# Performance work log

Hardware: AMD Instinct MI355X
Metric: run time of the kernel (lower is better)

The kernel has to match this reference:

```python
"""Hybrid bidirectional encoder trunk: DEPTH layers, each a single sandwich-normed
mixer sub-layer with parallel head groups (Hymba-style).

Per layer:
  h    = RMSNorm_pre(x)
  proj = h @ w_in   (one combined input projection; columns partitioned into
         A: q,k,v,gate | B: q,k,v,gate | C: c_q, c_kv, k_rope, gate)
  A: LongNet mixture of dilated sliding-window attentions, (window, dilation) in
     {(128,1),(512,4),(2048,16)}, keys gathered by stride (residue-class reshape),
     +-window/2 centred, ALiBi, the three patterns merged by softmax denominators
  B: windowed GQA (+-128 tokens) in banded 128-blocks with a learned per-head
     sink logit, ALiBi
  C: multi-head latent attention (low-rank q / kv, decoupled rotary key), full
     bidirectional, swept over 128-query blocks
  each branch output * SiLU(branch gate); concat over head groups -> w_o
  x    = x + RMSNorm_post(out)

Inputs:  x (BATCH, SEQ, D_MODEL) float32, positions (BATCH, SEQ) int32,
         per-layer weights stacked along a leading DEPTH axis.
Output:  (BATCH, SEQ, D_MODEL).
"""
import jax, jax.numpy as jnp
from jax import lax

D_MODEL = 1024
BATCH = 8
SEQ = 4096
DEPTH = 2

HEAD_DIM = 64
A_HEADS = 4
A_WIDTH = A_HEADS * HEAD_DIM
A_PATTERNS = ((128, 1), (512, 4), (2048, 16))
B_HEADS = 6
B_KV_HEADS = 2
B_GROUP = B_HEADS // B_KV_HEADS
B_WIDTH = B_HEADS * HEAD_DIM
B_KV_WIDTH = B_KV_HEADS * HEAD_DIM
B_WINDOW = 128
B_BLOCK = 128
C_HEADS = 6
C_NOPE = 64
C_ROPE = 32
C_V = 64
C_WIDTH = C_HEADS * C_V
Q_LORA = 256
KV_LORA = 128
ROPE_THETA = 10000.0
C_QBLOCK = 128
D_MIX = A_WIDTH + B_WIDTH + C_WIDTH
IN_SPLITS = (A_WIDTH, A_WIDTH, A_WIDTH, A_WIDTH,
             B_WIDTH, B_KV_WIDTH, B_KV_WIDTH, B_WIDTH,
             Q_LORA, KV_LORA, C_ROPE, C_WIDTH)
D_IN = 4 * A_WIDTH + 2 * B_WIDTH + 2 * B_KV_WIDTH + Q_LORA + KV_LORA + C_ROPE + C_WIDTH
N_ALIBI = A_HEADS + B_HEADS
RMS_EPS = 1e-6
NEG_INF = -1e30


def rmsnorm(x, g):
    xf = x.astype(jnp.float32)
    y = xf * lax.rsqrt(jnp.mean(xf * xf, axis=-1, keepdims=True) + RMS_EPS)
    return (y * g.astype(jnp.float32)).astype(x.dtype)


def split_cols(t, sizes):
    out, off = [], 0
    for s in sizes:
        out.append(t[..., off:off + s])
        off += s
    return out


def alibi_slopes():
    s = 2.0 ** (-8.0 * jnp.arange(1, N_ALIBI + 1, dtype=jnp.float32) / N_ALIBI)
    return s[B_HEADS:], s[:B_HEADS]


def rope(t, positions):
    half = C_ROPE // 2
    freq = ROPE_THETA ** (-2.0 * jnp.arange(half, dtype=jnp.float32) / C_ROPE)
    ang = positions.astype(jnp.float32)[..., None] * freq
    ang = ang.reshape(ang.shape[:2] + (1,) * (t.ndim - 3) + (half,))
    cos, sin = jnp.cos(ang), jnp.sin(ang)
    tf = t.astype(jnp.float32)
    t1, t2 = tf[..., :half], tf[..., half:]
    return jnp.concatenate([t1 * cos - t2 * sin, t1 * sin + t2 * cos], axis=-1).astype(t.dtype)


def banded_attention(q, k, v, half, blk, key_valid, dist_scale, slopes):
    """Centred local attention |i - j| <= half in banded blocks of size blk.
    q: (..., Hk, G, L, dh); k, v: (..., Hk, L, dh); key_valid broadcastable to (..., L);
    slopes: (Hk, G) ALiBi slopes, penalty -slope * |i - j| * dist_scale.
    Returns row max m, denominator l (..., Hk, G, L) and unnormalised sum acc (..., Hk, G, L, dh)."""
    *lead, hk, g, L, dh = q.shape
    nb = L // blk
    pad_kv = [(0, 0)] * (k.ndim - 2) + [(blk, blk), (0, 0)]
    kp = jnp.pad(k, pad_kv).reshape(k.shape[:-2] + (nb + 2, blk, dh))
    vp = jnp.pad(v, pad_kv).reshape(v.shape[:-2] + (nb + 2, blk, dh))
    kw = jnp.concatenate([kp[..., :-2, :, :], kp[..., 1:-1, :, :], kp[..., 2:, :, :]], axis=-2)
    vw = jnp.concatenate([vp[..., :-2, :, :], vp[..., 1:-1, :, :], vp[..., 2:, :, :]], axis=-2)
    valp = jnp.pad(key_valid, [(0, 0)] * (key_valid.ndim - 1) + [(blk, blk)], constant_values=False)
    valp = valp.reshape(key_valid.shape[:-1] + (nb + 2, blk))
    valw = jnp.concatenate([valp[..., :-2, :], valp[..., 1:-1, :], valp[..., 2:, :]], axis=-1)
    rel = jnp.arange(3 * blk)[None, :] - blk - jnp.arange(blk)[:, None]
    band = jnp.abs(rel) <= half
    bias = -slopes.astype(jnp.float32)[:, :, None, None, None] * (jnp.abs(rel) * dist_scale).astype(jnp.float32)
    qb = q.reshape(tuple(lead) + (hk, g, nb, blk, dh))
    s = jnp.einsum('...hgnqd,...hnkd->...hgnqk', qb, kw).astype(jnp.float32) * (dh ** -0.5) + bias
    mask = band & valw[..., None, None, :, None, :]
    s = jnp.where(mask, s, NEG_INF)
    m = jnp.max(s, axis=-1)
    p = jnp.exp(s - m[..., None])
    l = jnp.sum(p, axis=-1)
    acc = jnp.einsum('...hgnqk,...hnkd->...hgnqd', p, vw.astype(jnp.float32))
    shp = tuple(lead) + (hk, g, L)
    return m.reshape(shp), l.reshape(shp), acc.reshape(shp + (dh,))


def dilated_mixture(q, k, v, slopes_a):
    """q, k, v: (B, S, A_HEADS, dh). Each head attends, for every (window, dilation),
    to offsets 0, +-d, +-2d, ... up to +-window/2 (keys gathered by stride through the
    residue-class reshape t = j*d + r); the patterns are merged by softmax denominators."""
    B, S, H, dh = q.shape
    ms, ls, accs = [], [], []
    for window, d in A_PATTERNS:
        half = window // (2 * d)
        blk = half
        chunk = d * blk
        Sp = ((S + chunk - 1) // chunk) * chunk
        L = Sp // d

        def to_res(t):
            t = jnp.pad(t, [(0, 0), (0, Sp - S), (0, 0), (0, 0)])
            return t.reshape(B, L, d, H, dh).transpose(0, 2, 3, 1, 4)

        qr, kr, vr = to_res(q)[:, :, :, None], to_res(k), to_res(v)
        valid = (jnp.arange(L)[None, :] * d + jnp.arange(d)[:, None]) < S
        m, l, acc = banded_attention(qr, kr, vr, half, blk, valid, d, slopes_a[:, None])
        ms.append(m[:, :, :, 0].transpose(0, 3, 1, 2).reshape(B, Sp, H)[:, :S])
        ls.append(l[:, :, :, 0].transpose(0, 3, 1, 2).reshape(B, Sp, H)[:, :S])
        accs.append(acc[:, :, :, 0].transpose(0, 3, 1, 2, 4).reshape(B, Sp, H, dh)[:, :S])
    M = jnp.maximum(jnp.maximum(ms[0], ms[1]), ms[2])
    es = [jnp.exp(m - M) for m in ms]
    num = es[0][..., None] * accs[0] + es[1][..., None] * accs[1] + es[2][..., None] * accs[2]
    den = es[0] * ls[0] + es[1] * ls[1] + es[2] * ls[2]
    out = num / den[..., None]
    return out.reshape(B, S, H * dh).astype(q.dtype)


def windowed_gqa_sink(q, k, v, sink, slopes_b):
    """q: (B, S, B_HEADS, dh); k, v: (B, S, B_KV_HEADS, dh); sink: (B_HEADS,).
    Centred +-B_WINDOW window, ALiBi, sink logit added to each head's denominator."""
    B, S, _, dh = q.shape
    qg = q.reshape(B, S, B_KV_HEADS, B_GROUP, dh).transpose(0, 2, 3, 1, 4)
    kg = k.transpose(0, 2, 1, 3)
    vg = v.transpose(0, 2, 1, 3)
    valid = jnp.ones((S,), dtype=bool)
    m, l, acc = banded_attention(qg, kg, vg, B_WINDOW, B_BLOCK, valid, 1,
                                 slopes_b.reshape(B_KV_HEADS, B_GROUP))
    sk = sink.astype(jnp.float32).reshape(B_KV_HEADS, B_GROUP)[:, :, None]
    M = jnp.maximum(m, sk)
    e = jnp.exp(m - M)
    den = l * e + jnp.exp(sk - M)
    out = acc * (e / den)[..., None]
    return out.transpose(0, 3, 1, 2, 4).reshape(B, S, B_WIDTH).astype(q.dtype)


def mla(cq, ckv, kr, positions, q_norm_g, kv_norm_g, w_uq, w_ukv):
    """Multi-head latent attention, bidirectional. cq: (B,S,Q_LORA), ckv: (B,S,KV_LORA),
    kr: (B,S,C_ROPE) shared rotary key. Returns (B, S, C_WIDTH)."""
    B, S, _ = cq.shape
    q = (rmsnorm(cq, q_norm_g) @ w_uq).reshape(B, S, C_HEADS, C_NOPE + C_ROPE)
    q_nope = q[..., :C_NOPE]
    q_rope = rope(q[..., C_NOPE:], positions)
    kv = (rmsnorm(ckv, kv_norm_g) @ w_ukv).reshape(B, S, C_HEADS, C_NOPE + C_V)
    k_nope = kv[..., :C_NOPE]
    v32 = kv[..., C_NOPE:].astype(jnp.float32)
    k_rope = rope(kr, positions)
    nq = S // C_QBLOCK
    qn = q_nope.reshape(B, nq, C_QBLOCK, C_HEADS, C_NOPE).swapaxes(0, 1)
    qr = q_rope.reshape(B, nq, C_QBLOCK, C_HEADS, C_ROPE).swapaxes(0, 1)
    scale = (C_NOPE + C_ROPE) ** -0.5

    def block(args):
        qn_b, qr_b = args
        s = (jnp.einsum('bqhd,bkhd->bhqk', qn_b, k_nope)
             + jnp.einsum('bqhd,bkd->bhqk', qr_b, k_rope)).astype(jnp.float32) * scale
        p = jax.nn.softmax(s, axis=-1)
        return jnp.einsum('bhqk,bkhd->bqhd', p, v32)

    o = lax.map(block, (qn, qr))
    return o.swapaxes(0, 1).reshape(B, S, C_WIDTH).astype(cq.dtype)


def setup_inputs(seed: int = 0) -> dict:
    key = jax.random.key(seed)
    ks = jax.random.split(key, 13)
    f32 = jnp.float32
    x = jax.random.normal(ks[0], (BATCH, SEQ, D_MODEL), f32)
    offset = jax.random.randint(ks[1], (BATCH, 1), 0, 1024, dtype=jnp.int32)
    positions = (offset + jnp.arange(SEQ, dtype=jnp.int32)[None, :]).astype(jnp.int32)
    pre_norm = 1.0 + 0.02 * jax.random.normal(ks[2], (DEPTH, D_MODEL), f32)
    w_in = jax.random.normal(ks[3], (DEPTH, D_MODEL, D_IN), f32) * D_MODEL ** -0.5
    q_a_norm = 1.0 + 0.02 * jax.random.normal(ks[4], (DEPTH, Q_LORA), f32)
    kv_a_norm = 1.0 + 0.02 * jax.random.normal(ks[5], (DEPTH, KV_LORA), f32)
    w_uq = jax.random.normal(ks[6], (DEPTH, Q_LORA, C_HEADS * (C_NOPE + C_ROPE)), f32) * Q_LORA ** -0.5
    w_ukv = jax.random.normal(ks[7], (DEPTH, KV_LORA, C_HEADS * (C_NOPE + C_V)), f32) * KV_LORA ** -0.5
    sink = 0.5 * jax.random.normal(ks[8], (DEPTH, B_HEADS), f32)
    w_o = jax.random.normal(ks[9], (DEPTH, D_MIX, D_MODEL), f32) * D_MIX ** -0.5
    post_norm = 1.0 + 0.02 * jax.random.normal(ks[10], (DEPTH, D_MODEL), f32)
    return {"x": x, "positions": positions, "pre_norm": pre_norm, "w_in": w_in,
            "q_a_norm": q_a_norm, "kv_a_norm": kv_a_norm, "w_uq": w_uq, "w_ukv": w_ukv,
            "sink": sink, "w_o": w_o, "post_norm": post_norm}


def reference(x, positions, pre_norm, w_in, q_a_norm, kv_a_norm, w_uq, w_ukv, sink, w_o, post_norm):
    B, S, _ = x.shape
    slopes_a, slopes_b = alibi_slopes()
    for i in range(DEPTH):
        h = rmsnorm(x, pre_norm[i])
        proj = h @ w_in[i]
        (qa, ka, va, ga, qb, kb, vb, gb, cq, ckv, kr, gc) = split_cols(proj, IN_SPLITS)
        ya = dilated_mixture(qa.reshape(B, S, A_HEADS, HEAD_DIM), ka.reshape(B, S, A_HEADS, HEAD_DIM),
                             va.reshape(B, S, A_HEADS, HEAD_DIM), slopes_a) * jax.nn.silu(ga)
        yb = windowed_gqa_sink(qb.reshape(B, S, B_HEADS, HEAD_DIM), kb.reshape(B, S, B_KV_HEADS, HEAD_DIM),
                               vb.reshape(B, S, B_KV_HEADS, HEAD_DIM), sink[i], slopes_b) * jax.nn.silu(gb)
        yc = mla(cq, ckv, kr, positions, q_a_norm[i], kv_a_norm[i], w_uq[i], w_ukv[i]) * jax.nn.silu(gc)
        y = jnp.concatenate([ya, yb, yc], axis=-1) @ w_o[i]
        x = x + rmsnorm(y, post_norm[i])
    return x
```

## Files before the change

kernel.hip:

```cpp
#include <hip/hip_runtime.h>
#include <hip/hip_cooperative_groups.h>
#include <cstdint>
#include <cstdio>
#define WGM_GEMM1 4
#define WGM_OUT 4

constexpr int NBATCH = 8, SEQ = 4096, T = NBATCH * SEQ, DM = 1024, DIN = 2848, NP = 3072, DEPTH = 2;
constexpr int C_QA = 0, C_KA = 256, C_VA = 512, C_GA = 768, C_QB = 1024, C_KB = 1408, C_VB = 1536, C_GB = 1664,
              C_CQ = 2048, C_CKV = 2304, C_KR = 2432, C_GC = 2464;
constexpr int QC_LD = 576, KC_LD = 576, VC_LD = 384;
constexpr float LOG2E = 1.4426950408889634f;
constexpr float QS_AB = 0.125f * LOG2E;
constexpr float QS_C = 0.10206207261596575f * LOG2E;
constexpr float RMS_EPS = 1e-6f;

typedef unsigned short bf16_t;
typedef float f32x4 __attribute__((ext_vector_type(4)));
typedef unsigned u32x4 __attribute__((ext_vector_type(4)));
typedef unsigned u32x2 __attribute__((ext_vector_type(2)));

__device__ __forceinline__ int tid_opaque() { int t = threadIdx.x; asm volatile("" : "+v"(t)); return t; }
__device__ __forceinline__ float bf2f(bf16_t b) { return __uint_as_float((unsigned)b << 16); }
typedef float f32x2_t __attribute__((ext_vector_type(2))); typedef __bf16 bf16x2_t __attribute__((ext_vector_type(2)));
__device__ __forceinline__ unsigned pk2(float lo, float hi) { const f32x2_t v = {lo, hi}; const bf16x2_t b = __builtin_convertvector(v, bf16x2_t); return __builtin_bit_cast(unsigned, b); }
__device__ __forceinline__ unsigned f2bf(float f) { return pk2(f, 0.f) & 0xffffu; }
__device__ __forceinline__ float silu_f(float g) { return g * __builtin_amdgcn_rcpf(1.f + __builtin_amdgcn_exp2f(-g * LOG2E)); }
__device__ __forceinline__ int rope_perm(int r) { return r < 16 ? 2 * r : 2 * (r - 16) + 1; }
__device__ __forceinline__ float slope_all(int i) { return __builtin_amdgcn_exp2f(-0.8f * (float)(i + 1)); }

constexpr size_t MiB = 1u << 20;
constexpr size_t WS_CTL = 0;
constexpr size_t WS_WIN = 2 * MiB;
constexpr size_t WS_WUQ = 14 * MiB;
constexpr size_t WS_WUKV = 15 * MiB;
constexpr size_t WS_WO = 16 * MiB;
constexpr size_t WS_CS = 20 * MiB;
constexpr size_t WS_PARTQ = 24 * MiB;
constexpr size_t WS_PARTKV = 25 * MiB;
constexpr size_t WS_LSE1 = 26 * MiB;
constexpr size_t WS_LSE2 = 27 * MiB;
constexpr size_t WS_RINV = 28 * MiB;
constexpr size_t WS_XB = 32 * MiB;
constexpr size_t WS_PROJ = 96 * MiB;
constexpr size_t WS_QC = 288 * MiB;
constexpr size_t WS_KC = 324 * MiB;
constexpr size_t WS_VC = 360 * MiB;
constexpr size_t WS_OA1 = 384 * MiB;
constexpr size_t WS_OA2 = 400 * MiB;
constexpr size_t WS_YMIX = 416 * MiB;
constexpr size_t WS_Y = 96 * MiB;
constexpr size_t WS_END = 480 * MiB;

struct Params {
    const float* x; const int* pos; const float* pre_norm; const float* w_in; const float* q_norm; const float* kv_norm;
    const float* w_uq; const float* w_ukv; const float* sink; const float* w_o; const float* post_norm;
    float* out; unsigned char* ws;
};

template <int KIND, int NTH>
__device__ __forceinline__ void prep_tile(const float* W, const float* g, bf16_t* WT, int K, int N, int ldk, int tile, float* lds) {
    const int tid = threadIdx.x, ntn = (N + 63) / 64, kt = tile / ntn, nt = tile % ntn, k0 = kt * 64, n0 = nt * 64;
    constexpr int RPI = NTH / 64;
    for (int i = 0; i < 64 / RPI; ++i) { const int kk = i * RPI + (tid >> 6), nn = tid & 63, n = n0 + nn;
        float v = 0.f; if (n < N) v = W[(size_t)(k0 + kk) * N + n] * (g ? g[k0 + kk] : 1.f);
        lds[kk * 65 + nn] = v; }
    __syncthreads();
    for (int i = 0; i < 64 / RPI; ++i) { const int nn = i * RPI + (tid >> 6), kk = tid & 63, n = n0 + nn;
        if (n < N) { int dst = n; float sc = 1.f;
            if (KIND == 0) { if (n < 256 || (n >= C_QB && n < C_KB)) sc = QS_AB; if (n >= C_KR && n < C_GC) dst = C_KR + rope_perm(n - C_KR); }
            if (KIND == 1) { sc = QS_C; const int h = n / 96, w = n % 96; dst = h * 96 + (w < 64 ? w : 64 + rope_perm(w - 64)); }
            if (KIND == 2) { const int h = n / 128, w = n % 128; dst = (w < 64) ? h * 64 + w : 384 + h * 64 + (w - 64); }
            WT[(size_t)dst * ldk + k0 + kk] = (bf16_t)f2bf(lds[kk * 65 + nn] * sc); } }
    __syncthreads();
}
constexpr int TL_IN = 16 * 45, TL_UQ = 4 * 9, TL_UKV = 2 * 12, TL_O = 16 * 16, TL_LAYER = TL_IN + TL_UQ + TL_UKV + TL_O;
template <int NTH>
__device__ __forceinline__ void prologue_weights(const Params& p, float* lds, int bid, int nblk) {
    for (int it = bid; it < DEPTH * TL_LAYER; it += nblk) {
        const int l = it / TL_LAYER; int r = it % TL_LAYER;
        bf16_t* win = (bf16_t*)(p.ws + WS_WIN) + (size_t)l * NP * DM; bf16_t* wuq = (bf16_t*)(p.ws + WS_WUQ) + (size_t)l * 768 * 256;
        bf16_t* wukv = (bf16_t*)(p.ws + WS_WUKV) + (size_t)l * 768 * 256; bf16_t* wo = (bf16_t*)(p.ws + WS_WO) + (size_t)l * DM * DM;
        if (r < TL_IN) { prep_tile<0, NTH>(p.w_in + (size_t)l * DM * DIN, p.pre_norm + l * DM, win, DM, DIN, DM, r, lds); continue; } r -= TL_IN;
        if (r < TL_UQ) { prep_tile<1, NTH>(p.w_uq + (size_t)l * 256 * 576, p.q_norm + l * 256, wuq, 256, 576, 256, r, lds); continue; } r -= TL_UQ;
        if (r < TL_UKV) { prep_tile<2, NTH>(p.w_ukv + (size_t)l * 128 * 768, p.kv_norm + l * 128, wukv, 128, 768, 256, r, lds); continue; } r -= TL_UKV;
        prep_tile<3, NTH>(p.w_o + (size_t)l * DM * DM, nullptr, wo, DM, DM, DM, r, lds);
    }
    const int gt = bid * NTH + threadIdx.x, ng = nblk * NTH;
    for (int l = 0; l < DEPTH; ++l) {
        unsigned* a = (unsigned*)((bf16_t*)(p.ws + WS_WIN) + (size_t)l * NP * DM + (size_t)DIN * DM);
        for (int i = gt; i < (NP - DIN) * DM / 2; i += ng) a[i] = 0u;
        unsigned* b = (unsigned*)((bf16_t*)(p.ws + WS_WUQ) + (size_t)l * 768 * 256 + (size_t)576 * 256);
        for (int i = gt; i < 192 * 256 / 2; i += ng) b[i] = 0u;
        unsigned* c = (unsigned*)((bf16_t*)(p.ws + WS_WUKV) + (size_t)l * 768 * 256);
        for (int i = gt; i < 768 * 64; i += ng) { const int row = i / 64, cw = i % 64; c[row * 128 + 64 + cw] = 0u; }
    }
}
__device__ __forceinline__ void prologue_rope(const Params& p, int gt, int ng) {
    float2* cs = (float2*)(p.ws + WS_CS);
    for (int i = gt; i < T * 16; i += ng) { const int t = i >> 4, f = i & 15;
        const float freq = __builtin_amdgcn_exp2f(-(float)f * (13.287712379549449f / 16.f));
        const float ang = (float)p.pos[t] * freq;
        double rev = (double)ang * 0.15915494309189535; rev -= __builtin_rint(rev);
        const float rv = (float)rev;
        cs[i] = make_float2(__builtin_amdgcn_cosf(rv), __builtin_amdgcn_sinf(rv)); }
}
__device__ __forceinline__ float wave_sum(float v) {
#pragma unroll
    for (int o = 1; o < 64; o <<= 1) v += __shfl_xor(v, o);
    return v;
}
template <int MODE>
__device__ __forceinline__ void row_pass(const float* x, const bf16_t* xbin, const bf16_t* y, const float* g, float* out, bf16_t* xb, float* rinv, int gw, int ngw, int lane) {
    constexpr int R = 2;
    for (int m0 = gw; m0 < T; m0 += R * ngw) {
        f32x4 v[R][4], w[R][4]; float ri[R];
#pragma unroll
        for (int rr = 0; rr < R; ++rr) { const int m = m0 + rr * ngw; if (m < T) {
            if (MODE >= 1) { const u32x2* xr = (const u32x2*)(xbin + (size_t)m * DM) + lane; ri[rr] = rinv[m];
#pragma unroll
                for (int j = 0; j < 4; ++j) { const u32x2 xx = xr[64 * j]; v[rr][j] = (f32x4){__uint_as_float(xx.x << 16), __uint_as_float(xx.x & 0xffff0000u), __uint_as_float(xx.y << 16), __uint_as_float(xx.y & 0xffff0000u)}; } }
            else { const f32x4* xr = (const f32x4*)(x + (size_t)m * DM) + lane;
#pragma unroll
                for (int j = 0; j < 4; ++j) v[rr][j] = xr[64 * j]; }
            if (MODE >= 1) { const u32x2* yr = (const u32x2*)(y + (size_t)m * DM) + lane;
#pragma unroll
                for (int j = 0; j < 4; ++j) { const u32x2 yy = yr[64 * j]; w[rr][j] = (f32x4){__uint_as_float(yy.x << 16), __uint_as_float(yy.x & 0xffff0000u), __uint_as_float(yy.y << 16), __uint_as_float(yy.y & 0xffff0000u)}; } } } }
#pragma unroll
        for (int rr = 0; rr < R; ++rr) { const int m = m0 + rr * ngw; if (m < T) {
            if (MODE >= 1) {
#pragma unroll
                for (int j = 0; j < 4; ++j) v[rr][j] = v[rr][j] * ri[rr]; }
            if (MODE >= 1) { float s = 0.f;
#pragma unroll
                for (int j = 0; j < 4; ++j) s += (w[rr][j].x * w[rr][j].x + w[rr][j].y * w[rr][j].y) + (w[rr][j].z * w[rr][j].z + w[rr][j].w * w[rr][j].w);
                const float rs = 1.f / sqrtf(wave_sum(s) * (1.f / DM) + RMS_EPS);
#pragma unroll
                for (int j = 0; j < 4; ++j) { const f32x4 gg = ((const f32x4*)g)[lane + 64 * j]; v[rr][j] = v[rr][j] + w[rr][j] * rs * gg; if (MODE == 2) ((f32x4*)(out + (size_t)m * DM))[lane + 64 * j] = v[rr][j]; } }
            if (MODE <= 1) { float s = 0.f;
#pragma unroll
                for (int j = 0; j < 4; ++j) s += (v[rr][j].x * v[rr][j].x + v[rr][j].y * v[rr][j].y) + (v[rr][j].z * v[rr][j].z + v[rr][j].w * v[rr][j].w);
                const float ms = sqrtf(wave_sum(s) * (1.f / DM) + RMS_EPS), rs = 1.f / ms;
                if (lane == 0) rinv[m] = ms;
                u32x2* o8 = (u32x2*)(xb + (size_t)m * DM) + lane;
#pragma unroll
                for (int j = 0; j < 4; ++j) { u32x2 o; o.x = pk2(v[rr][j].x * rs, v[rr][j].y * rs); o.y = pk2(v[rr][j].z * rs, v[rr][j].w * rs); o8[64 * j] = o; } } } }
    }
}
__device__ __forceinline__ void kr_rope_pass(const Params& p, int gt, int ng) {
    const bf16_t* proj = (const bf16_t*)(p.ws + WS_PROJ); bf16_t* kc = (bf16_t*)(p.ws + WS_KC); const float2* cs = (const float2*)(p.ws + WS_CS);
    for (int i = gt; i < T * 16; i += ng) { const int t = i >> 4, f = i & 15;
        const unsigned w = *(const unsigned*)(proj + (size_t)t * NP + C_KR + 2 * f);
        const float t1 = bf2f((bf16_t)(w & 0xffffu)), t2 = bf2f((bf16_t)(w >> 16)); const float2 c = cs[i];
        const unsigned o = pk2(t1 * c.x - t2 * c.y, t1 * c.y + t2 * c.x);
#pragma unroll
        for (int h = 0; h < 6; ++h) *(unsigned*)(kc + (size_t)t * KC_LD + h * 96 + 64 + 2 * f) = o; }
}

struct EpProj { bf16_t* O;
    __device__ __forceinline__ void apply8(int row, int col, const float* v) const {
        if (col >= DIN) return;
        u32x4 w; w.x = pk2(v[0], v[1]); w.y = pk2(v[2], v[3]); w.z = pk2(v[4], v[5]); w.w = pk2(v[6], v[7]); *(u32x4*)(O + (size_t)row * NP + col) = w; } };
struct EpQ { bf16_t* O; const float* part;
    __device__ __forceinline__ float rowscale(int row) const { const f32x4 pp = *(const f32x4*)(part + (size_t)row * 4); return 1.f / sqrtf(((pp.x + pp.y) + (pp.z + pp.w)) * (1.f / 256.f) + RMS_EPS); }
    __device__ __forceinline__ void apply8s(int row, int col, const float* v, float rs) const {
        if (col >= 576) return;
        u32x4 w; w.x = pk2(v[0] * rs, v[1] * rs); w.y = pk2(v[2] * rs, v[3] * rs); w.z = pk2(v[4] * rs, v[5] * rs); w.w = pk2(v[6] * rs, v[7] * rs); *(u32x4*)(O + (size_t)row * QC_LD + col) = w; } };
struct EpKV { bf16_t* Kc; bf16_t* Vc; const float* part;
    __device__ __forceinline__ float rowscale(int row) const { const f32x4 pp = *(const f32x4*)(part + (size_t)row * 4); return 1.f / sqrtf(((pp.x + pp.y) + (pp.z + pp.w)) * (1.f / 128.f) + RMS_EPS); }
    __device__ __forceinline__ void apply8s(int row, int col, const float* v, float rs) const {
        u32x4 w; w.x = pk2(v[0] * rs, v[1] * rs); w.y = pk2(v[2] * rs, v[3] * rs); w.z = pk2(v[4] * rs, v[5] * rs); w.w = pk2(v[6] * rs, v[7] * rs);
        if (col < 384) { const int h = col >> 6; *(u32x4*)(Kc + (size_t)row * KC_LD + h * 96 + (col & 63)) = w; }
        else *(u32x4*)(Vc + (size_t)row * VC_LD + (col - 384)) = w; } };
struct EpY { bf16_t* O;
    __device__ __forceinline__ void apply8(int row, int col, const float* v) const {
        u32x4 w; w.x = pk2(v[0], v[1]); w.y = pk2(v[2], v[3]); w.z = pk2(v[4], v[5]); w.w = pk2(v[6], v[7]); *(u32x4*)(O + (size_t)row * DM + col) = w; } };
struct EpF32 { float* O;
    __device__ __forceinline__ void apply8(int row, int col, const float* v) const {
        f32x4* o = (f32x4*)(O + (size_t)row * DM + col); o[0] = (f32x4){v[0], v[1], v[2], v[3]}; o[1] = (f32x4){v[4], v[5], v[6], v[7]}; } };


namespace pg8 {
#define PG8_LAS __attribute__((address_space(3)))
typedef short bf16x8 __attribute__((ext_vector_type(8)));
constexpr int BM = 256, BK = 64, HALF = 128, HTB = HALF * BK * 2  , STAGE_BYTES = 8 * HTB, NXCD = 8, WGM = 4;
__host__ __device__ __forceinline__ int lds_byte(int r, int c) { const int st = (r >> 4) * 2 + (c >> 5), rr = r & 15, cc = c & 31, ob = rr * 64 + cc * 2; return st * 1024 + (ob ^ (((ob >> 9) & 1) << 5)); }
__host__ __device__ __forceinline__ void stage_rc(int b, int& R, int& C) { const int st = b / 1024, sb = b % 1024, swz = sb ^ (((sb >> 9) & 1) << 5); R = (st >> 1) * 16 + swz / 64; C = (st & 1) * 32 + (swz % 64) / 2; }
__host__ __device__ __forceinline__ int perm32(int rho) { const int n = rho >> 4, i = rho & 15; return 8 * (i >> 2) + 4 * n + (i & 3); }
struct Unit { int pm, pn; };
struct Gemm { const bf16_t* A; const bf16_t* Bt; int lda, ldb, K; };
struct StaticOrder {
    int nM, nN, nwg, G, c, wgm;
    __host__ __device__ void init(int M, int N, int G_, int c_, int wgm_ = WGM) { nM = M / BM; nN = N / BM; nwg = nM * nN; G = G_; c = c_; wgm = wgm_; }
    __host__ __device__ bool next(int i, Unit& u) const {
        const long L = (long)i * G + c; if (L >= nwg) return false;
        int wgid = (int)L; { const int q = nwg / NXCD, r = nwg % NXCD, xcd = wgid % NXCD, off = wgid / NXCD; wgid = (xcd < r ? xcd * (q + 1) : r * (q + 1) + (xcd - r) * q) + off; }
        const int nig = wgm * nN, gid = wgid / nig, fm = gid * wgm, gsz = (nM - fm) < wgm ? (nM - fm) : wgm;
        u.pm = fm + ((wgid % nig) % gsz); u.pn = (wgid % nig) / gsz; return true;
    }
    __device__ __forceinline__ void a_ready(const Unit&) const {}
    __device__ __forceinline__ void done(const Unit&) const {}
};
struct RangeOrder {
    int lo, cnt, nN, G, c, i0;
    __device__ void init(int lo_, int cnt_, int nN_, int G_, int c_) { lo = lo_; cnt = cnt_; nN = nN_; G = G_; c = c_; i0 = (c >= lo) ? 0 : (lo - c + G - 1) / G; }
    __device__ bool next(int i, Unit& u) const { const int Lg = (i0 + i) * G + c - lo; if (Lg >= cnt) return false; u.pm = Lg / nN; u.pn = Lg % nN; return true; }
    __device__ __forceinline__ void a_ready(const Unit&) const {}
    __device__ __forceinline__ void done(const Unit&) const {}
};
template <class E8, bool SSQ, bool ROWSCALE = false> struct EpiWrap {
    static constexpr bool PERM = true, AFTER_DRAIN = false;
    E8 e; float* partq; float* partkv;
    __device__ __forceinline__ void operator()(const f32x4 (&acc)[2][2][4][2], const Unit& u, int wr, int wc, int fr, int fq) const {
        const int row0 = u.pm * BM + wr * 64 + fr, col0 = u.pn * BM + wc * 32 + 8 * fq;
        float rsc[2][4];
        if constexpr (ROWSCALE) {
#pragma unroll
            for (int ai = 0; ai < 2; ++ai)
#pragma unroll
                for (int m = 0; m < 4; ++m) rsc[ai][m] = e.rowscale(row0 + ai * HALF + m * 16); }
#pragma unroll
        for (int ai = 0; ai < 2; ++ai)
#pragma unroll
            for (int m = 0; m < 4; ++m) { const int row = row0 + ai * HALF + m * 16;
#pragma unroll
                for (int bj = 0; bj < 2; ++bj) { const f32x4 a = acc[ai][bj][m][0], b = acc[ai][bj][m][1]; const float v[8] = {a[0], a[1], a[2], a[3], b[0], b[1], b[2], b[3]};
                    if constexpr (ROWSCALE) e.apply8s(row, col0 + bj * HALF, v, rsc[ai][m]); else e.apply8(row, col0 + bj * HALF, v); }
                }
        if (SSQ && (u.pn == C_CQ / 256 || u.pn == C_CKV / 256)) { const bool isq = (u.pn == C_CQ / 256); float* part = isq ? partq : partkv;
#pragma unroll
            for (int ai = 0; ai < 2; ++ai)
#pragma unroll
                for (int m = 0; m < 4; ++m) { float s = 0.f;
#pragma unroll
                    for (int n = 0; n < 2; ++n) { const f32x4 a = acc[ai][0][m][n]; s += (a[0] * a[0] + a[1] * a[1]) + (a[2] * a[2] + a[3] * a[3]); }
                    if (isq) {
#pragma unroll
                        for (int n = 0; n < 2; ++n) { const f32x4 a = acc[ai][1][m][n]; s += (a[0] * a[0] + a[1] * a[1]) + (a[2] * a[2] + a[3] * a[3]); } }
                    s += __shfl_xor(s, 16); s += __shfl_xor(s, 32);
                    if (fq == 0) part[(size_t)(row0 + ai * HALF + m * 16) * 4 + wc] = s; } }
    }
};
template <class Epi, class Sched, bool ALIGN_EPI = false, bool SP2 = false>
__device__ __forceinline__ void gemm_phase(PG8_LAS unsigned char* lds, const Gemm g, const Sched& S, const Epi& E) {
    const int tid = tid_opaque(), wid = __builtin_amdgcn_readfirstlane(tid >> 6), lane = tid & 63, wr = wid >> 2, wc = wid & 3, fr = lane & 15, fq = lane >> 4;
    const int K = g.K, nt = K / BK, lda = g.lda, ldb = g.ldb;
    unsigned voffA[2], voffB[2];
#pragma unroll
    for (int i = 0; i < 2; ++i) { int R, C; stage_rc(tid * 16 + i * 8192, R, C); const int Rb = Epi::PERM ? ((R & ~31) + perm32(R & 31)) : R;
        voffA[i] = (unsigned)(R * lda + C) * 2u; voffB[i] = (unsigned)(Rb * ldb + C) * 2u; }
    const size_t kstep = (size_t)(BK * 2);
    const size_t hsA = (size_t)HALF * lda * 2, hsB = (size_t)HALF * ldb * 2;
    const size_t tsA = 2 * hsA, tsB = 2 * hsB;
    const unsigned ldsw = (unsigned)wid * 1024u;
    const int aoff = lds_byte(wr * 64 + fr, fq * 8), boff = lds_byte(wc * 32 + fr, fq * 8);
#define PG8_SA(b, h) (((b) * 2 + (h)) * HTB)
#define PG8_SB(b, h) ((4 + (b) * 2 + (h)) * HTB)
#define PG8_STAGE(bufoff, gbase, voff) do { _Pragma("unroll") for (int _i = 0; _i < 2; ++_i) \
        __builtin_amdgcn_global_load_lds((const unsigned*)((const char*)(gbase) + (voff)[_i]), (PG8_LAS unsigned*)(lds + (bufoff) + ldsw + _i * 8192), 16, 0, 0); } while (0)
#define PG8_LDA(dst, b, h) do { _Pragma("unroll") for (int m = 0; m < 4; ++m) _Pragma("unroll") for (int k = 0; k < 2; ++k) dst[m][k] = *(const PG8_LAS bf16x8*)(lds + PG8_SA(b, h) + aoff + m * 2048 + k * 1024); } while (0)
#define PG8_LDB(dst, b, h) do { _Pragma("unroll") for (int n = 0; n < 2; ++n) _Pragma("unroll") for (int k = 0; k < 2; ++k) dst[n][k] = *(const PG8_LAS bf16x8*)(lds + PG8_SB(b, h) + boff + n * 2048 + k * 1024); } while (0)
#define PG8_MMA(ai, bj, At, Bt) do { __builtin_amdgcn_s_setprio(1); _Pragma("unroll") for (int m = 0; m < 4; ++m) _Pragma("unroll") for (int n = 0; n < 2; ++n) _Pragma("unroll") for (int k = 0; k < 2; ++k) \
        acc[ai][bj][m][n] = __builtin_amdgcn_mfma_f32_16x16x32_bf16(Bt[n][k], At[m][k], acc[ai][bj][m][n], 0, 0, 0); __builtin_amdgcn_s_setprio(0); } while (0)
#define PG8_WAIT_V(n) asm volatile("s_waitcnt vmcnt(" #n ")" ::: "memory")
#define PG8_WAIT_L(n) asm volatile("s_waitcnt lgkmcnt(" #n ")" ::: "memory")
#define PG8_BAR __builtin_amdgcn_s_barrier()
#define PG8_SCHED __builtin_amdgcn_sched_barrier(0)
    Unit cur, nxt; int ui = 0;
    if (!S.next(0, cur)) return;
    f32x4 acc[2][2][4][2];
#pragma unroll
    for (int a = 0; a < 2; ++a)
#pragma unroll
        for (int b = 0; b < 2; ++b)
#pragma unroll
            for (int m = 0; m < 4; ++m)
#pragma unroll
                for (int n = 0; n < 2; ++n) acc[a][b][m][n] = (f32x4){0.f, 0.f, 0.f, 0.f};
    bf16x8 At[4][2], B0[2][2], B1[2][2];
    const char* cA = (const char*)g.A + (size_t)cur.pm * tsA; const char* cB = (const char*)g.Bt + (size_t)cur.pn * tsB;
    S.a_ready(cur);
    if constexpr (SP2) {
        PG8_STAGE(PG8_SB(0, 0), cB, voffB); PG8_STAGE(PG8_SB(0, 1), cB + hsB, voffB); PG8_STAGE(PG8_SA(0, 0), cA, voffA); PG8_STAGE(PG8_SA(0, 1), cA + hsA, voffA);
        if (wr == 1) PG8_BAR;
        PG8_WAIT_V(2); PG8_BAR;
        PG8_STAGE(PG8_SB(1, 0), cB + kstep, voffB); PG8_STAGE(PG8_SA(1, 0), cA + kstep, voffA); PG8_STAGE(PG8_SB(1, 1), cB + hsB + kstep, voffB);
        PG8_WAIT_V(6); PG8_BAR;
    } else {
        PG8_STAGE(PG8_SB(0, 0), cB, voffB); PG8_STAGE(PG8_SA(0, 0), cA, voffA); PG8_STAGE(PG8_SB(0, 1), cB + hsB, voffB); PG8_STAGE(PG8_SA(0, 1), cA + hsA, voffA);
        if (wr == 1) PG8_BAR;
        PG8_WAIT_V(4); PG8_BAR;
        PG8_STAGE(PG8_SB(1, 0), cB + kstep, voffB); PG8_STAGE(PG8_SA(1, 0), cA + kstep, voffA); PG8_STAGE(PG8_SB(1, 1), cB + hsB + kstep, voffB);
        PG8_WAIT_V(6); PG8_BAR;
    }
    for (;;) {
        const bool has_next = S.next(ui + 1, nxt);
        const char* nA = has_next ? (const char*)g.A + (size_t)nxt.pm * tsA : cA; const char* nB = has_next ? (const char*)g.Bt + (size_t)nxt.pn * tsB : cB;
#pragma unroll 1
        for (int t = 0; t < nt; t += 2) {
            const bool last = (t == nt - 2);
            const char* a1 = cA + (size_t)(t + 1) * kstep;
            const char* a2 = last ? nA : cA + (size_t)(t + 2) * kstep; const char* b2 = last ? nB : cB + (size_t)(t + 2) * kstep;
            const char* a3 = a2 + kstep; const char* b3 = b2 + kstep;
            if (last && has_next) S.a_ready(nxt);
            if constexpr (SP2) {
            PG8_LDB(B0, 0, 0); PG8_LDB(B1, 0, 1); PG8_SCHED; PG8_LDA(At, 0, 0); PG8_STAGE(PG8_SA(1, 1), a1 + hsA, voffA);
            PG8_WAIT_V(8); PG8_WAIT_L(0); PG8_BAR; PG8_MMA(0, 0, At, B0); PG8_MMA(0, 1, At, B1); PG8_BAR; PG8_SCHED;
            PG8_LDA(At, 0, 1); PG8_STAGE(PG8_SB(0, 0), b2, voffB); PG8_STAGE(PG8_SB(0, 1), b2 + hsB, voffB); PG8_STAGE(PG8_SA(0, 0), a2, voffA);
            PG8_WAIT_V(8); PG8_WAIT_L(0); PG8_BAR; PG8_MMA(1, 0, At, B0); PG8_MMA(1, 1, At, B1); PG8_BAR; PG8_SCHED;
            PG8_LDB(B0, 1, 0); PG8_LDB(B1, 1, 1); PG8_SCHED; PG8_LDA(At, 1, 0); PG8_STAGE(PG8_SA(0, 1), a2 + hsA, voffA);
            PG8_WAIT_V(8); PG8_WAIT_L(0); PG8_BAR; PG8_MMA(0, 0, At, B0); PG8_MMA(0, 1, At, B1); PG8_BAR; PG8_SCHED;
            PG8_LDA(At, 1, 1); PG8_STAGE(PG8_SB(1, 0), b3, voffB); PG8_STAGE(PG8_SB(1, 1), b3 + hsB, voffB); PG8_STAGE(PG8_SA(1, 0), a3, voffA);
            PG8_WAIT_V(8); PG8_WAIT_L(0); PG8_BAR; PG8_MMA(1, 0, At, B0); PG8_MMA(1, 1, At, B1); PG8_BAR; PG8_SCHED;
            } else {
            PG8_LDB(B0, 0, 0); PG8_SCHED; PG8_LDA(At, 0, 0); PG8_STAGE(PG8_SA(1, 1), a1 + hsA, voffA);
            PG8_WAIT_L(8); PG8_BAR; PG8_WAIT_L(0); PG8_MMA(0, 0, At, B0); PG8_BAR; PG8_SCHED;
            PG8_LDB(B1, 0, 1); PG8_STAGE(PG8_SB(0, 0), b2, voffB);
            PG8_BAR; PG8_WAIT_L(0); PG8_MMA(0, 1, At, B1); PG8_BAR;
            PG8_LDA(At, 0, 1); PG8_STAGE(PG8_SA(0, 0), a2, voffA);
            PG8_BAR; PG8_WAIT_L(0); PG8_MMA(1, 0, At, B0); PG8_BAR; PG8_SCHED;
            PG8_STAGE(PG8_SB(0, 1), b2 + hsB, voffB);
            PG8_WAIT_V(6); PG8_BAR; PG8_MMA(1, 1, At, B1); PG8_BAR;
            PG8_LDB(B0, 1, 0); PG8_SCHED; PG8_LDA(At, 1, 0); PG8_STAGE(PG8_SA(0, 1), a2 + hsA, voffA);
            PG8_WAIT_L(8); PG8_BAR; PG8_WAIT_L(0); PG8_MMA(0, 0, At, B0); PG8_BAR; PG8_SCHED;
            PG8_LDB(B1, 1, 1); PG8_STAGE(PG8_SB(1, 0), b3, voffB);
            PG8_BAR; PG8_WAIT_L(0); PG8_MMA(0, 1, At, B1); PG8_BAR;
            PG8_LDA(At, 1, 1); PG8_STAGE(PG8_SA(1, 0), a3, voffA);
            PG8_BAR; PG8_WAIT_L(0); PG8_MMA(1, 0, At, B0); PG8_BAR; PG8_SCHED;
            PG8_STAGE(PG8_SB(1, 1), b3 + hsB, voffB);
            PG8_WAIT_V(6); PG8_BAR; PG8_MMA(1, 1, At, B1); PG8_BAR;
            }
        }
        if constexpr (ALIGN_EPI) { if (wr == 0) PG8_BAR; }
        if constexpr (!Epi::AFTER_DRAIN) { E(acc, cur, wr, wc, fr, fq); S.done(cur); }
        if (!has_next) break;
#pragma unroll
        for (int a = 0; a < 2; ++a)
#pragma unroll
            for (int b = 0; b < 2; ++b)
#pragma unroll
                for (int m = 0; m < 4; ++m)
#pragma unroll
                    for (int n = 0; n < 2; ++n) acc[a][b][m][n] = (f32x4){0.f, 0.f, 0.f, 0.f};
        cur = nxt; cA = nA; cB = nB; ++ui;
        if constexpr (ALIGN_EPI) { if (wr == 1) PG8_BAR; }
    }
    PG8_WAIT_V(0);
    if constexpr (!ALIGN_EPI) { if (wr == 0) PG8_BAR; }
    PG8_BAR;
    if constexpr (Epi::AFTER_DRAIN) { E.fused(acc, cur, wr, wc, fr, fq, lds, wid, lane); S.done(cur); }
#undef PG8_SA
#undef PG8_SB
#undef PG8_STAGE
#undef PG8_LDA
#undef PG8_LDB
#undef PG8_MMA
#undef PG8_WAIT_V
#undef PG8_WAIT_L
#undef PG8_BAR
#undef PG8_SCHED
}
}

namespace att {
typedef short bf16x8 __attribute__((ext_vector_type(8)));
typedef short s16x4 __attribute__((ext_vector_type(4)));
typedef float f32x16 __attribute__((ext_vector_type(16)));
#define ALAS __attribute__((address_space(3)))
#define SBAR() __builtin_amdgcn_sched_barrier(0)
constexpr float THR2 = 11.5f;
constexpr int KP64 = 144, KP96 = 208, VTB = 8192;
__device__ __forceinline__ int crow(int r, int hi) { return (r & 3) + 8 * (r >> 2) + 4 * hi; }
__device__ __forceinline__ unsigned cvtpk(float lo, float hi) { unsigned r; asm volatile("v_cvt_pk_bf16_f32 %0, %1, %2" : "=v"(r) : "v"(lo), "v"(hi)); return r; }
__device__ __forceinline__ int v_st(int k, int c) { const int kk = (k & ~0xC) | ((k & 4) << 1) | ((k & 8) >> 1); return ((kk >> 3) * 2 + (c >> 5)) * 512 + ((kk & 7) * 32 + (c & 31)) * 2; }
__device__ __forceinline__ int v_rd_base(int lane) { return ((lane & 3) << 3) | (((lane >> 2) & 3) << 6) | (((lane >> 4) & 1) << 5) | (((lane >> 5) & 1) << 8); }
constexpr int v_rd_off(int d0, int ks, int half) { return d0 * 512 + ks * 2048 + half * 1024; }
typedef short v4i16_t __attribute__((ext_vector_type(4)));
template <int OFF> __device__ __forceinline__ s16x4 tr_read(int vb) {
    return __builtin_bit_cast(s16x4, __builtin_amdgcn_ds_read_tr16_b64_v4i16((ALAS v4i16_t*)(uintptr_t)(unsigned)(vb + OFF))); }
template <int D0> __device__ __forceinline__ void pv_one(f32x16& od, int vb, bf16x8 pa0, bf16x8 pa1, bf16x8 pa2, bf16x8 pa3) {
    const s16x4 l0 = tr_read<v_rd_off(D0, 0, 0)>(vb), h0 = tr_read<v_rd_off(D0, 0, 1)>(vb), l1 = tr_read<v_rd_off(D0, 1, 0)>(vb), h1 = tr_read<v_rd_off(D0, 1, 1)>(vb);
    const s16x4 l2 = tr_read<v_rd_off(D0, 2, 0)>(vb), h2 = tr_read<v_rd_off(D0, 2, 1)>(vb), l3 = tr_read<v_rd_off(D0, 3, 0)>(vb), h3 = tr_read<v_rd_off(D0, 3, 1)>(vb);
#define ATT_PK(L, H) (bf16x8){L[0], L[1], L[2], L[3], H[0], H[1], H[2], H[3]}
    od = __builtin_amdgcn_mfma_f32_32x32x16_bf16(pa0, ATT_PK(l0, h0), od, 0, 0, 0);
    od = __builtin_amdgcn_mfma_f32_32x32x16_bf16(pa1, ATT_PK(l1, h1), od, 0, 0, 0);
    od = __builtin_amdgcn_mfma_f32_32x32x16_bf16(pa2, ATT_PK(l2, h2), od, 0, 0, 0);
    od = __builtin_amdgcn_mfma_f32_32x32x16_bf16(pa3, ATT_PK(l3, h3), od, 0, 0, 0);
#undef ATT_PK
}
__device__ __forceinline__ void pv2(f32x16* o, int vb, bf16x8 pa0, bf16x8 pa1, bf16x8 pa2, bf16x8 pa3) { pv_one<0>(o[0], vb, pa0, pa1, pa2, pa3); pv_one<1>(o[1], vb, pa0, pa1, pa2, pa3); }
template <int NK, int PITCH> __device__ __forceinline__ void qkt(f32x16& p0, f32x16& p1, const ALAS unsigned char* Ks, const bf16x8* qr, int r32, int hi) {
    p0 = f32x16{}; p1 = f32x16{};
#pragma unroll
    for (int d0 = 0; d0 < NK; ++d0) { const int cb = (d0 * 16 + hi * 8) * 2;
        const bf16x8 b0 = *(const ALAS bf16x8*)(Ks + r32 * PITCH + cb);
        const bf16x8 b1 = *(const ALAS bf16x8*)(Ks + (32 + r32) * PITCH + cb);
        p0 = __builtin_amdgcn_mfma_f32_32x32x16_bf16(b0, qr[d0], p0, 0, 0, 0);
        p1 = __builtin_amdgcn_mfma_f32_32x32x16_bf16(b1, qr[d0], p1, 0, 0, 0); }
}
__device__ __forceinline__ void partialSM(f32x16& p0, f32x16& p1, float& m_reg, float& alpha) {
    float pmax = p0[0];
#pragma unroll
    for (int r = 1; r < 16; ++r) pmax = fmaxf(pmax, p0[r]);
#pragma unroll
    for (int r = 0; r < 16; ++r) pmax = fmaxf(pmax, p1[r]);
    { auto rr = __builtin_amdgcn_permlane32_swap(__float_as_uint(pmax), __float_as_uint(pmax), false, false); pmax = fmaxf(__uint_as_float(rr[0]), __uint_as_float(rr[1])); }
    float mn;
    if (__builtin_expect(__all(pmax - m_reg <= THR2), 1)) { mn = m_reg; alpha = 1.f; }
    else { mn = fmaxf(m_reg, pmax); alpha = __builtin_amdgcn_exp2f(m_reg - mn); m_reg = mn; }
#pragma unroll
    for (int r = 0; r < 16; ++r) { p0[r] -= mn; p1[r] -= mn; }
#pragma unroll
    for (int r = 0; r < 16; ++r) p0[r] = __builtin_amdgcn_exp2f(p0[r]);
}
template <int NK, int PITCH> __device__ __forceinline__ void qkt_neg(f32x16& p0, f32x16& p1, const ALAS unsigned char* Ks, const bf16x8* qr, const f32x16& negm, int r32, int hi) {
#pragma unroll
    for (int d0 = 0; d0 < NK; ++d0) { const int cb = (d0 * 16 + hi * 8) * 2;
        const bf16x8 b0 = *(const ALAS bf16x8*)(Ks + r32 * PITCH + cb);
        const bf16x8 b1 = *(const ALAS bf16x8*)(Ks + (32 + r32) * PITCH + cb);
        if (d0 == 0) { p0 = __builtin_amdgcn_mfma_f32_32x32x16_bf16(b0, qr[0], negm, 0, 0, 0); p1 = __builtin_amdgcn_mfma_f32_32x32x16_bf16(b1, qr[0], negm, 0, 0, 0); }
        else { p0 = __builtin_amdgcn_mfma_f32_32x32x16_bf16(b0, qr[d0], p0, 0, 0, 0); p1 = __builtin_amdgcn_mfma_f32_32x32x16_bf16(b1, qr[d0], p1, 0, 0, 0); } }
}
__device__ __forceinline__ float rowmax32(const f32x16& p0, const f32x16& p1) {
    float pmax = p0[0];
#pragma unroll
    for (int r = 1; r < 16; ++r) pmax = fmaxf(pmax, p0[r]);
#pragma unroll
    for (int r = 0; r < 16; ++r) pmax = fmaxf(pmax, p1[r]);
    auto rr = __builtin_amdgcn_permlane32_swap(__float_as_uint(pmax), __float_as_uint(pmax), false, false); return fmaxf(__uint_as_float(rr[0]), __uint_as_float(rr[1]));
}
__device__ __forceinline__ void partialSM_first(f32x16& p0, f32x16& p1, float& m_reg, f32x16& negm, float& alpha) {
    const float pmax = rowmax32(p0, p1); m_reg = pmax; alpha = 0.f;
#pragma unroll
    for (int r = 0; r < 16; ++r) { p0[r] -= pmax; p1[r] -= pmax; negm[r] = -pmax; }
    asm volatile("" : "+v"(negm));
#pragma unroll
    for (int r = 0; r < 16; ++r) p0[r] = __builtin_amdgcn_exp2f(p0[r]);
}
__device__ __forceinline__ void partialSM_rel(f32x16& p0, f32x16& p1, float& m_reg, f32x16& negm, float& alpha) {
    const float pmax = rowmax32(p0, p1);
    if (__builtin_expect(__all(pmax <= THR2), 1)) { alpha = 1.f; }
    else { const float dl = fmaxf(pmax, 0.f); m_reg += dl; alpha = __builtin_amdgcn_exp2f(-dl);
#pragma unroll
        for (int r = 0; r < 16; ++r) { p0[r] -= dl; p1[r] -= dl; negm[r] = -m_reg; }
        asm volatile("" : "+v"(negm)); }
#pragma unroll
    for (int r = 0; r < 16; ++r) p0[r] = __builtin_amdgcn_exp2f(p0[r]);
}
__device__ __forceinline__ void finishSM(f32x16& p0, f32x16& p1, float alpha, float& l_reg, bf16x8& pa0, bf16x8& pa1, bf16x8& pa2, bf16x8& pa3) {
#pragma unroll
    for (int r = 0; r < 16; ++r) p1[r] = __builtin_amdgcn_exp2f(p1[r]);
    float ps = 0.f;
#pragma unroll
    for (int r = 0; r < 16; ++r) ps += p0[r];
#pragma unroll
    for (int r = 0; r < 16; ++r) ps += p1[r];
    { auto rr = __builtin_amdgcn_permlane32_swap(__float_as_uint(ps), __float_as_uint(ps), false, false); ps = __uint_as_float(rr[0]) + __uint_as_float(rr[1]); }
    l_reg = l_reg * alpha + ps;
#define ATT_PK4(P, BASE, OUT) do { unsigned a0 = cvtpk(P[BASE + 0], P[BASE + 1]), a1 = cvtpk(P[BASE + 2], P[BASE + 3]); \
    unsigned b0 = cvtpk(P[BASE + 4], P[BASE + 5]), b1 = cvtpk(P[BASE + 6], P[BASE + 7]); \
    auto r0 = __builtin_amdgcn_permlane32_swap(a0, b0, false, false); auto r1 = __builtin_amdgcn_permlane32_swap(a1, b1, false, false); \
    u32x4 w = {r0[0], r1[0], r0[1], r1[1]}; OUT = __builtin_bit_cast(bf16x8, w); } while (0)
    ATT_PK4(p0, 0, pa0); ATT_PK4(p0, 8, pa1); ATT_PK4(p1, 0, pa2); ATT_PK4(p1, 8, pa3);
#undef ATT_PK4
}
#define ATT_RESC(a, al_l) do { if (__any((a) < 1.f)) { if (hi == 0) (al_l)[r32] = (a); asm volatile("s_waitcnt lgkmcnt(0)" ::: "memory"); \
    _Pragma("unroll") for (int d_ = 0; d_ < 2; ++d_) _Pragma("unroll") for (int r_ = 0; r_ < 16; ++r_) o[d_][r_] *= (al_l)[crow(r_, hi)]; } } while (0)
__device__ __forceinline__ void unpack8(const u32x4 w, float* f) {
#pragma unroll
    for (int j = 0; j < 4; ++j) { f[2 * j] = __uint_as_float(w[j] << 16); f[2 * j + 1] = __uint_as_float(w[j] & 0xffff0000u); }
}
__device__ __forceinline__ u32x4 pack8(const float* f) { u32x4 w; w.x = pk2(f[0], f[1]); w.y = pk2(f[2], f[3]); w.z = pk2(f[4], f[5]); w.w = pk2(f[6], f[7]); return w; }

__device__ __forceinline__ int cv_st(int k, int sc) { return (sc >> 2) * 4096 + k * 64 + (sc & 3) * 16; }
__device__ __forceinline__ int cv_rd_base(int lane) { return ((lane >> 4) & 1) * 32 + (lane & 3) * 8 + (4 * (lane >> 5) + ((lane & 15) >> 2)) * 64; }
__device__ __forceinline__ bf16x8 c_frag_rt(int vb, int d0, int ks) { const s16x4 l = tr_read<0>(vb + d0 * 4096 + ks * 1024), h = tr_read<512>(vb + d0 * 4096 + ks * 1024); return (bf16x8){l[0], l[1], l[2], l[3], h[0], h[1], h[2], h[3]}; }
__device__ __forceinline__ void finishSM_pack(f32x16& p0, f32x16& p1, float alpha, float& l_reg, bf16x8 (&pa)[4]) {
#pragma unroll
    for (int r = 0; r < 16; ++r) p1[r] = __builtin_amdgcn_exp2f(p1[r]);
    float ps = 0.f;
#pragma unroll
    for (int r = 0; r < 16; ++r) ps += p0[r];
#pragma unroll
    for (int r = 0; r < 16; ++r) ps += p1[r];
    { auto rr = __builtin_amdgcn_permlane32_swap(__float_as_uint(ps), __float_as_uint(ps), false, false); ps = __uint_as_float(rr[0]) + __uint_as_float(rr[1]); }
    l_reg = l_reg * alpha + ps;
    { u32x4 w = {cvtpk(p0[0], p0[1]), cvtpk(p0[2], p0[3]), cvtpk(p0[4], p0[5]), cvtpk(p0[6], p0[7])}; pa[0] = __builtin_bit_cast(bf16x8, w); }
    { u32x4 w = {cvtpk(p0[8], p0[9]), cvtpk(p0[10], p0[11]), cvtpk(p0[12], p0[13]), cvtpk(p0[14], p0[15])}; pa[1] = __builtin_bit_cast(bf16x8, w); }
    { u32x4 w = {cvtpk(p1[0], p1[1]), cvtpk(p1[2], p1[3]), cvtpk(p1[4], p1[5]), cvtpk(p1[6], p1[7])}; pa[2] = __builtin_bit_cast(bf16x8, w); }
    { u32x4 w = {cvtpk(p1[8], p1[9]), cvtpk(p1[10], p1[11]), cvtpk(p1[12], p1[13]), cvtpk(p1[14], p1[15])}; pa[3] = __builtin_bit_cast(bf16x8, w); }
}
template <int I> __device__ __forceinline__ bf16x8 c_frag(int vb, const ALAS unsigned char* Kb) {
    if constexpr (I < 8) { constexpr int d0 = I & 1, ks = I >> 1; const s16x4 l = tr_read<d0 * 4096 + ks * 1024>(vb), h = tr_read<d0 * 4096 + ks * 1024 + 512>(vb); return (bf16x8){l[0], l[1], l[2], l[3], h[0], h[1], h[2], h[3]}; }
    else { constexpr int d0 = (I - 8) >> 1, half = (I - 8) & 1; return *(const ALAS bf16x8*)(Kb + half * 32 * KP96 + d0 * 32); }
}
template <int I> struct CMSeg {
    static __device__ __forceinline__ void run(f32x16* o, f32x16& p0, f32x16& p1, bf16x8 (&F)[4], const bf16x8 (&pa)[4], const bf16x8* qr, const f32x16& negm, int vb, const ALAS unsigned char* Kb) {
        if constexpr (I < 8) { o[I & 1] = __builtin_amdgcn_mfma_f32_32x32x16_bf16(pa[I >> 1], F[I & 3], o[I & 1], 0, 0, 0); }
        else { constexpr int d0 = (I - 8) >> 1, half = (I - 8) & 1;
            if constexpr (half == 0) { if constexpr (d0 == 0) p0 = __builtin_amdgcn_mfma_f32_32x32x16_bf16(F[I & 3], qr[0], negm, 0, 0, 0); else p0 = __builtin_amdgcn_mfma_f32_32x32x16_bf16(F[I & 3], qr[d0], p0, 0, 0, 0); }
            else { if constexpr (d0 == 0) p1 = __builtin_amdgcn_mfma_f32_32x32x16_bf16(F[I & 3], qr[0], negm, 0, 0, 0); else p1 = __builtin_amdgcn_mfma_f32_32x32x16_bf16(F[I & 3], qr[d0], p1, 0, 0, 0); } }
        if constexpr (I + 4 < 20) F[I & 3] = c_frag<I + 4>(vb, Kb);
        SBAR();
        if constexpr (I + 1 < 20) CMSeg<I + 1>::run(o, p0, p1, F, pa, qr, negm, vb, Kb);
    }
};
__device__ __forceinline__ void c_mseg(f32x16* o, f32x16& p0, f32x16& p1, const bf16x8 (&pa)[4], const bf16x8* qr, const f32x16& negm, int vb, const ALAS unsigned char* Kb) {
    bf16x8 F[4]; SBAR();
    F[0] = c_frag<0>(vb, Kb); F[1] = c_frag<1>(vb, Kb); F[2] = c_frag<2>(vb, Kb); F[3] = c_frag<3>(vb, Kb); SBAR();
    CMSeg<0>::run(o, p0, p1, F, pa, qr, negm, vb, Kb);
}

constexpr int C2_KB = 128 * KP96, C2_VB = 2 * VTB, C_LDS_K = 0, C_LDS_V = 2 * C2_KB, C_LDS_WS = C_LDS_V + 3 * C2_VB, C_LDS_STG = C_LDS_WS + 8 * 256, C_LDS_END = C_LDS_STG + 8 * 4096;
template <int F> __device__ __forceinline__ bf16x8 c2_frag(int vb, const ALAS unsigned char* Kb) {
    if constexpr (F < 16) { constexpr int sub = F >> 3, f = F & 7, d0 = f & 1, ks = f >> 1; const s16x4 l = tr_read<sub * VTB + d0 * 4096 + ks * 1024>(vb), h = tr_read<sub * VTB + d0 * 4096 + ks * 1024 + 512>(vb);
        return (bf16x8){l[0], l[1], l[2], l[3], h[0], h[1], h[2], h[3]}; }
    else { constexpr int f = F - 16, sub = f / 12, g = f % 12, d0 = g >> 1, half = g & 1; return *(const ALAS bf16x8*)(Kb + (sub * 64 + half * 32) * KP96 + d0 * 32); }
}
template <int I> struct C2MSeg {
    static __device__ __forceinline__ void run(f32x16* o, f32x16 (&p)[4], bf16x8 (&F)[4], const bf16x8 (&pa)[8], const bf16x8* qr, const f32x16& negm, int vb, const ALAS unsigned char* Kb) {
        if constexpr (I < 16) { constexpr int sub = I >> 3, f = I & 7; o[f & 1] = __builtin_amdgcn_mfma_f32_32x32x16_bf16(pa[sub * 4 + (f >> 1)], F[I & 3], o[f & 1], 0, 0, 0); }
        else { constexpr int f = I - 16, sub = f / 12, g = f % 12, d0 = g >> 1, half = g & 1, idx = sub * 2 + half;
            if constexpr (d0 == 0) p[idx] = __builtin_amdgcn_mfma_f32_32x32x16_bf16(F[I & 3], qr[0], negm, 0, 0, 0); else p[idx] = __builtin_amdgcn_mfma_f32_32x32x16_bf16(F[I & 3], qr[d0], p[idx], 0, 0, 0); }
        if constexpr (I + 4 < 40) F[I & 3] = c2_frag<I + 4>(vb, Kb);
        SBAR();
        if constexpr (I + 1 < 40) C2MSeg<I + 1>::run(o, p, F, pa, qr, negm, vb, Kb);
    }
};
__device__ __forceinline__ void c2_mseg(f32x16* o, f32x16 (&p)[4], const bf16x8 (&pa)[8], const bf16x8* qr, const f32x16& negm, int vb, const ALAS unsigned char* Kb) {
    bf16x8 F[4]; SBAR();
    F[0] = c2_frag<0>(vb, Kb); F[1] = c2_frag<1>(vb, Kb); F[2] = c2_frag<2>(vb, Kb); F[3] = c2_frag<3>(vb, Kb); SBAR();
    C2MSeg<0>::run(o, p, F, pa, qr, negm, vb, Kb);
}
__device__ __forceinline__ float rowmax64(const f32x16 (&p)[4]) {
    float pmax = p[0][0];
#pragma unroll
    for (int i = 0; i < 4; ++i)
#pragma unroll
        for (int r = 0; r < 16; ++r) pmax = fmaxf(pmax, p[i][r]);
    auto rr = __builtin_amdgcn_permlane32_swap(__float_as_uint(pmax), __float_as_uint(pmax), false, false); return fmaxf(__uint_as_float(rr[0]), __uint_as_float(rr[1]));
}
__device__ __forceinline__ void partialSM4_first(f32x16 (&p)[4], float& m_reg, f32x16& negm, float& alpha) {
    const float pmax = rowmax64(p); m_reg = pmax; alpha = 0.f;
#pragma unroll
    for (int i = 0; i < 4; ++i)
#pragma unroll
        for (int r = 0; r < 16; ++r) p[i][r] -= pmax;
#pragma unroll
    for (int r = 0; r < 16; ++r) negm[r] = -pmax;
    asm volatile("" : "+v"(negm));
}
__device__ __forceinline__ void partialSM4_rel(f32x16 (&p)[4], float& m_reg, f32x16& negm, float& alpha) {
    const float pmax = rowmax64(p);
    if (__builtin_expect(__all(pmax <= THR2), 1)) { alpha = 1.f; }
    else { const float dl = fmaxf(pmax, 0.f); m_reg += dl; alpha = __builtin_amdgcn_exp2f(-dl);
#pragma unroll
        for (int i = 0; i < 4; ++i)
#pragma unroll
            for (int r = 0; r < 16; ++r) p[i][r] -= dl;
#pragma unroll
        for (int r = 0; r < 16; ++r) negm[r] = -m_reg;
        asm volatile("" : "+v"(negm)); }
}
__device__ __forceinline__ void finishSM4_pack(f32x16 (&p)[4], float alpha, float& l_reg, bf16x8 (&pa)[8]) {
    float ps = 0.f;
#pragma unroll
    for (int i = 0; i < 4; ++i)
#pragma unroll
        for (int r = 0; r < 16; ++r) { p[i][r] = __builtin_amdgcn_exp2f(p[i][r]); ps += p[i][r]; }
    { auto rr = __builtin_amdgcn_permlane32_swap(__float_as_uint(ps), __float_as_uint(ps), false, false); ps = __uint_as_float(rr[0]) + __uint_as_float(rr[1]); }
    l_reg = l_reg * alpha + ps;
#pragma unroll
    for (int i = 0; i < 4; ++i) {
        { u32x4 w = {cvtpk(p[i][0], p[i][1]), cvtpk(p[i][2], p[i][3]), cvtpk(p[i][4], p[i][5]), cvtpk(p[i][6], p[i][7])}; pa[2 * i] = __builtin_bit_cast(bf16x8, w); }
        { u32x4 w = {cvtpk(p[i][8], p[i][9]), cvtpk(p[i][10], p[i][11]), cvtpk(p[i][12], p[i][13]), cvtpk(p[i][14], p[i][15])}; pa[2 * i + 1] = __builtin_bit_cast(bf16x8, w); } }
}
enum { BK_A_PART = 0, BK_A_MERGE = 1, BK_B = 2 };
template <int KIND> __device__ __forceinline__ void band_prefetch(const Params& p, bf16x8 (&sk)[8], bf16x8 (&sv)[8], int tid);
__device__ __forceinline__ void attn_c_run(const Params& p, int u0, int G, ALAS unsigned char* lds, bf16x8 (&bsk)[8], bf16x8 (&bsv)[8]) {
    const int tid = tid_opaque(), wid = __builtin_amdgcn_readfirstlane(tid >> 6), lane = tid & 63, r32 = lane & 31, hi = lane >> 5;
    if (u0 >= 768) return;
    const bf16_t* qc = (const bf16_t*)(p.ws + WS_QC);
    ALAS unsigned char* K_lds = lds + C_LDS_K; ALAS unsigned char* V_lds = lds + C_LDS_V;
    ALAS float* wsf = (ALAS float*)(lds + C_LDS_WS) + wid * 64; ALAS float* li_l = wsf; ALAS float* al_l = wsf + 32;
    ALAS bf16_t* stg = (ALAS bf16_t*)(lds + C_LDS_STG) + wid * 2048;
    const int sr = tid >> 3, sc = tid & 7, sr2 = tid >> 2, sc2 = 8 + (tid & 3);
    const int kdst = sr * KP96 + sc * 16, kdst2 = sr2 * KP96 + sc2 * 16, vdst = cv_st(sr, sc);
    const int vb0 = (int)(uintptr_t)V_lds + cv_rd_base(lane);
    const ALAS unsigned char* Kb0 = K_lds + r32 * KP96 + hi * 16;
    bf16x8 skA, skB, skR, svA, svB, qr[6];
#define C_UNIT_PTRS(U, KS_, KS2_, VS_, QROW_) do { const int b_ = (U) / 96, h_ = ((U) >> 4) % 6, qb_ = (U) & 15; \
        const bf16_t* kc_ = (const bf16_t*)(p.ws + WS_KC) + (size_t)b_ * SEQ * KC_LD + h_ * 96; const bf16_t* vc_ = (const bf16_t*)(p.ws + WS_VC) + (size_t)b_ * SEQ * VC_LD + h_ * 64; \
        KS_ = kc_ + (size_t)sr * KC_LD + sc * 8; KS2_ = kc_ + (size_t)sr2 * KC_LD + sc2 * 8; VS_ = vc_ + (size_t)sr * VC_LD + sc * 8; QROW_ = (size_t)b_ * SEQ + qb_ * 256 + wid * 32; } while (0)
#define C_SLOAD(t) do { skA = *(const bf16x8*)(ksrc + (size_t)(t) * 128 * KC_LD); skB = *(const bf16x8*)(ksrc + ((size_t)(t) * 128 + 64) * KC_LD); skR = *(const bf16x8*)(ksrc2 + (size_t)(t) * 128 * KC_LD); \
        svA = *(const bf16x8*)(vsrc + (size_t)(t) * 128 * VC_LD); svB = *(const bf16x8*)(vsrc + ((size_t)(t) * 128 + 64) * VC_LD); } while (0)
    const bf16_t* ksrc; const bf16_t* ksrc2; const bf16_t* vsrc; size_t qrow0; int u = u0;
    C_UNIT_PTRS(u, ksrc, ksrc2, vsrc, qrow0);
    C_SLOAD(0);
#pragma unroll
    for (int d0 = 0; d0 < 6; ++d0) qr[d0] = *(const bf16x8*)(qc + (qrow0 + r32) * QC_LD + ((u >> 4) % 6) * 96 + d0 * 16 + hi * 8);
  for (;;) {
    const int h = (u >> 4) % 6;
    float m_reg = 0.f, l_reg = 0.f; f32x16 o[2]; o[0] = f32x16{}; o[1] = f32x16{}; f32x16 negm = f32x16{};
    { const float2* cs = (const float2*)(p.ws + WS_CS) + (qrow0 + r32) * 16;
#pragma unroll
      for (int d0 = 4; d0 < 6; ++d0) { float f[8]; unpack8(__builtin_bit_cast(u32x4, qr[d0]), f);
#pragma unroll
          for (int j = 0; j < 4; ++j) { const float2 c = cs[8 * (d0 - 4) + 4 * hi + j]; const float t1 = f[2 * j], t2 = f[2 * j + 1]; f[2 * j] = t1 * c.x - t2 * c.y; f[2 * j + 1] = t1 * c.y + t2 * c.x; }
          qr[d0] = __builtin_bit_cast(bf16x8, pack8(f)); } }
#define C_SWRITE(ks, vs) do { *(ALAS bf16x8*)(K_lds + (ks) * C2_KB + kdst) = skA; *(ALAS bf16x8*)(K_lds + (ks) * C2_KB + 64 * KP96 + kdst) = skB; *(ALAS bf16x8*)(K_lds + (ks) * C2_KB + kdst2) = skR; \
        *(ALAS bf16x8*)(V_lds + (vs) * C2_VB + vdst) = svA; *(ALAS bf16x8*)(V_lds + (vs) * C2_VB + VTB + vdst) = svB; } while (0)
#define C_HBAR() do { SBAR(); asm volatile("s_waitcnt lgkmcnt(0)" ::: "memory"); __builtin_amdgcn_s_barrier(); asm volatile("" ::: "memory"); SBAR(); } while (0)
    f32x16 pp[4]; float alpha; bf16x8 pa[8]; constexpr int NT = SEQ / 128; const bool lag = wid >= 4;
    int v_prev = 2, v_cur = 0, v_next = 1;
#define C_VROT() do { const int t_ = v_prev; v_prev = v_cur; v_cur = v_next; v_next = t_; } while (0)
#define C_STAGE(T, KSN) do { if ((T) + 1 < NT) { C_SWRITE(KSN, v_next); if ((T) + 2 < NT) C_SLOAD((T) + 2); } } while (0)
#define C_STEP(T, KS) do { \
        C_STAGE(T, 1 - (KS)); \
        c2_mseg(o, pp, pa, qr, negm, vb0 + v_prev * C2_VB, Kb0 + (KS) * C2_KB); \
        C_HBAR(); \
        partialSM4_rel(pp, m_reg, negm, alpha); ATT_RESC(alpha, al_l); finishSM4_pack(pp, alpha, l_reg, pa); \
        C_HBAR(); C_VROT(); } while (0)
    C_SWRITE(0, 0); C_SLOAD(1); __syncthreads();
    if (lag) C_HBAR();
    C_STAGE(0, 1);
    { qkt<6, KP96>(pp[0], pp[1], K_lds, qr, r32, hi); qkt<6, KP96>(pp[2], pp[3], K_lds + 64 * KP96, qr, r32, hi); }
    C_HBAR();
    partialSM4_first(pp, m_reg, negm, alpha); finishSM4_pack(pp, alpha, l_reg, pa);
    C_HBAR(); C_VROT();
    for (int t = 1; t + 1 < NT; t += 2) { C_STEP(t, 1); C_STEP(t + 1, 0); }
    const int un = u + G; const bf16_t* nks; const bf16_t* nks2; const bf16_t* nvs; size_t nqrow = 0;
    if (un < 768) { C_UNIT_PTRS(un, nks, nks2, nvs, nqrow);
        skA = *(const bf16x8*)(nks); skB = *(const bf16x8*)(nks + (size_t)64 * KC_LD); skR = *(const bf16x8*)(nks2); svA = *(const bf16x8*)(nvs); svB = *(const bf16x8*)(nvs + (size_t)64 * VC_LD); }
    c2_mseg(o, pp, pa, qr, negm, vb0 + v_prev * C2_VB, Kb0 + C2_KB);
    if (un < 768) {
#pragma unroll
        for (int d0 = 0; d0 < 6; ++d0) qr[d0] = *(const bf16x8*)(qc + (nqrow + r32) * QC_LD + ((un >> 4) % 6) * 96 + d0 * 16 + hi * 8); }
    C_HBAR();
    partialSM4_rel(pp, m_reg, negm, alpha); ATT_RESC(alpha, al_l); finishSM4_pack(pp, alpha, l_reg, pa);
    C_HBAR(); C_VROT();
    u32x4 gpre[4];
    { const bf16_t* projg = (const bf16_t*)(p.ws + WS_PROJ);
#pragma unroll
      for (int i = 0; i < 4; ++i) gpre[i] = *(const u32x4*)(projg + (qrow0 + i * 8 + (lane >> 3)) * NP + C_GC + h * 64 + (lane & 7) * 8); }
    { const int vbl = vb0 + v_prev * C2_VB;
#pragma unroll
      for (int sub = 0; sub < 2; ++sub)
#pragma unroll
        for (int ks = 0; ks < 4; ++ks) { o[0] = __builtin_amdgcn_mfma_f32_32x32x16_bf16(pa[sub * 4 + ks], c_frag_rt(vbl + sub * VTB, 0, ks), o[0], 0, 0, 0); o[1] = __builtin_amdgcn_mfma_f32_32x32x16_bf16(pa[sub * 4 + ks], c_frag_rt(vbl + sub * VTB, 1, ks), o[1], 0, 0, 0); } }
    if (!lag) C_HBAR();
    if (hi == 0) li_l[r32] = l_reg; asm volatile("s_waitcnt lgkmcnt(0)" ::: "memory");
#pragma unroll
    for (int r = 0; r < 16; ++r) { const int orow = crow(r, hi); const float rl = __builtin_amdgcn_rcpf(li_l[orow]);
#pragma unroll
        for (int d0 = 0; d0 < 2; ++d0) stg[orow * 64 + d0 * 32 + r32] = (bf16_t)f2bf(o[d0][r] * rl); }
    asm volatile("s_waitcnt lgkmcnt(0)" ::: "memory");
    const bf16_t* proj = (const bf16_t*)(p.ws + WS_PROJ); bf16_t* ym = (bf16_t*)(p.ws + WS_YMIX);
#pragma unroll
    for (int i = 0; i < 4; ++i) { const int row = i * 8 + (lane >> 3), ch = lane & 7; const size_t tok = qrow0 + row;
        const u32x4 ov = *(const ALAS u32x4*)(stg + row * 64 + ch * 8); const u32x4 gv = gpre[i];
        float of[8], gf[8]; unpack8(ov, of); unpack8(gv, gf);
#pragma unroll
        for (int j = 0; j < 8; ++j) of[j] *= silu_f(gf[j]);
        *(u32x4*)(ym + tok * DM + 640 + h * 64 + ch * 8) = pack8(of); }
    __syncthreads();
    if (un >= 768) break;
    u = un; ksrc = nks; ksrc2 = nks2; vsrc = nvs; qrow0 = nqrow;
  }
#undef C_UNIT_PTRS
#undef C_VROT
#undef C_STAGE
#undef C_STEP
#undef C_HBAR
#undef C_SLOAD
#undef C_SWRITE
}

template <int F> __device__ __forceinline__ bf16x8 bq_frag(const ALAS unsigned char* Kb) { constexpr int d0 = F >> 1, half = F & 1; return *(const ALAS bf16x8*)(Kb + half * 32 * KP64 + d0 * 32); }
template <int F> __device__ __forceinline__ bf16x8 bv_frag(int vb) { constexpr int d0 = F & 1, ks = F >> 1; const s16x4 l = tr_read<v_rd_off(d0, ks, 0)>(vb), h = tr_read<v_rd_off(d0, ks, 1)>(vb); return (bf16x8){l[0], l[1], l[2], l[3], h[0], h[1], h[2], h[3]}; }
template <int I> struct BandQK { static __device__ __forceinline__ void run(f32x16& p0, f32x16& p1, bf16x8 (&F)[4], const bf16x8* qr, const ALAS unsigned char* Kb) {
        constexpr int d0 = I >> 1, half = I & 1;
        if constexpr (half == 0) { if constexpr (d0 == 0) p0 = __builtin_amdgcn_mfma_f32_32x32x16_bf16(F[I & 3], qr[0], f32x16{}, 0, 0, 0); else p0 = __builtin_amdgcn_mfma_f32_32x32x16_bf16(F[I & 3], qr[d0], p0, 0, 0, 0); }
        else { if constexpr (d0 == 0) p1 = __builtin_amdgcn_mfma_f32_32x32x16_bf16(F[I & 3], qr[0], f32x16{}, 0, 0, 0); else p1 = __builtin_amdgcn_mfma_f32_32x32x16_bf16(F[I & 3], qr[d0], p1, 0, 0, 0); }
        if constexpr (I + 4 < 8) F[I & 3] = bq_frag<I + 4>(Kb);
        SBAR();
        if constexpr (I + 1 < 8) BandQK<I + 1>::run(p0, p1, F, qr, Kb); } };
__device__ __forceinline__ void band_qk(f32x16& p0, f32x16& p1, const bf16x8* qr, const ALAS unsigned char* Kb) {
    bf16x8 F[4]; SBAR(); F[0] = bq_frag<0>(Kb); F[1] = bq_frag<1>(Kb); F[2] = bq_frag<2>(Kb); F[3] = bq_frag<3>(Kb); SBAR();
    BandQK<0>::run(p0, p1, F, qr, Kb);
}
template <int I> struct BandPV { static __device__ __forceinline__ void run(f32x16* o, bf16x8 (&F)[4], const bf16x8 (&pa)[4], int vb) {
        o[I & 1] = __builtin_amdgcn_mfma_f32_32x32x16_bf16(pa[I >> 1], F[I & 3], o[I & 1], 0, 0, 0);
        if constexpr (I + 4 < 8) F[I & 3] = bv_frag<I + 4>(vb);
        SBAR();
        if constexpr (I + 1 < 8) BandPV<I + 1>::run(o, F, pa, vb); } };
template <int C> __device__ __forceinline__ float add_const(float a) { float r; asm("v_add_f32_e32 %0, %2, %1" : "=v"(r) : "v"(a), "n"(__builtin_bit_cast(int, (float)C))); return r; }
__device__ __forceinline__ float fma_abs(float a, float b_abs, float c) { float r; asm("v_fma_f32 %0, %1, |%2|, %3" : "=v"(r) : "v"(a), "v"(b_abs), "v"(c)); return r; }
template <int R> __device__ __forceinline__ void band_bias(f32x16& p0, f32x16& p1, float relb, float nsl) {
    constexpr int C = (R & 3) + 8 * (R >> 2);
    p0[R] = fma_abs(nsl, add_const<C>(relb), p0[R]); p1[R] = fma_abs(nsl, add_const<C + 32>(relb), p1[R]);
    if constexpr (R + 1 < 16) band_bias<R + 1>(p0, p1, relb, nsl);
}
template <int R> __device__ __forceinline__ void band_bias_mask(f32x16& p0, f32x16& p1, float relb, float relbm, float hwf, float nsl, float ninf) {
    constexpr int C = (R & 3) + 8 * (R >> 2);
    const float v0 = fma_abs(nsl, add_const<C>(relb), p0[R]), v1 = fma_abs(nsl, add_const<C + 32>(relb), p1[R]);
    p0[R] = (__builtin_fabsf(add_const<C>(relbm)) <= hwf) ? v0 : ninf; p1[R] = (__builtin_fabsf(add_const<C + 32>(relbm)) <= hwf) ? v1 : ninf;
    if constexpr (R + 1 < 16) band_bias_mask<R + 1>(p0, p1, relb, relbm, hwf, nsl, ninf);
}
struct BandU { const bf16_t* q; const bf16_t* k; const bf16_t* v; bf16_t* opart; float* lsepart; size_t rs, tok0; int d, Q0, L, h; float slope2; };
constexpr int BL_KT = 64 * KP64, BL_V = 8 * BL_KT, BL_WS = BL_V + 8 * VTB, BL_STG = BL_WS + 8 * 512, BL_END = BL_STG + 8 * 2048;
__device__ __forceinline__ void band_make_a(const Params& p, int pat, int u, BandU& D) {
    const int d = pat == 0 ? 1 : (pat == 1 ? 4 : 16), b = u >> 6, h = (u >> 4) & 3, w = u & 15, r = w % d, nb = w / d;
    const bf16_t* proj = (const bf16_t*)(p.ws + WS_PROJ) + ((size_t)b * SEQ + r) * NP;
    D.q = proj + C_QA + h * 64; D.k = proj + C_KA + h * 64; D.v = proj + C_VA + h * 64; D.rs = (size_t)d * NP; D.tok0 = (size_t)b * SEQ + r; D.d = d; D.Q0 = 256 * nb; D.L = SEQ / d; D.h = h;
    D.slope2 = slope_all(6 + h) * LOG2E * (float)d;
    D.opart = (bf16_t*)(p.ws + (pat == 0 ? WS_OA1 : WS_OA2)); D.lsepart = (float*)(p.ws + (pat == 0 ? WS_LSE1 : WS_LSE2));
}
__device__ __forceinline__ void band_make_b(const Params& p, int u, BandU& D) {
    const int b = u >> 5, g = (u >> 4) & 1, nb = u & 15;
    const bf16_t* proj = (const bf16_t*)(p.ws + WS_PROJ) + (size_t)b * SEQ * NP;
    D.q = proj + C_QB + g * 192; D.k = proj + C_KB + g * 64; D.v = proj + C_VB + g * 64; D.rs = NP; D.tok0 = (size_t)b * SEQ; D.d = 1; D.Q0 = 256 * nb; D.L = SEQ; D.h = g * 3; D.slope2 = 0.f; D.opart = nullptr; D.lsepart = nullptr;
}
template <int KIND> __device__ __forceinline__ bool band_item(const Params& p, int k, BandU& D) {
    const int G = gridDim.x, bx = blockIdx.x, c = (G % 8 == 0) ? (bx % 8) * (G / 8) + bx / 8 : bx;
    const int nA = c < 512 ? (512 - c + G - 1) / G : 0, nB = c < 256 ? (256 - c + G - 1) / G : 0;
    if (KIND == BK_A_PART) { if (k >= 2 * nA) return false; if (k < nA) band_make_a(p, 0, c + k * G, D); else band_make_a(p, 1, c + (k - nA) * G, D); return true; }
    if (KIND == BK_A_MERGE) { if (k >= nA) return false; band_make_a(p, 2, c + k * G, D); return true; }
    if (k >= nB) return false; band_make_b(p, c + k * G, D); return true;
}
template <int KIND> __device__ __forceinline__ void band_prefetch(const Params& p, bf16x8 (&sk)[8], bf16x8 (&sv)[8], int tid) {
    constexpr int W = KIND == BK_B ? 128 : 64; const int sr = tid >> 3, sc = tid & 7; BandU D;
    if (band_item<KIND>(p, 0, D)) {
#pragma unroll
        for (int it = 0; it < 6; ++it) { int jk = D.Q0 - W + it * 64 + sr; jk = jk < 0 ? 0 : (jk >= D.L ? D.L - 1 : jk);
            sk[it] = *(const bf16x8*)(D.k + (size_t)jk * D.rs + sc * 8); sv[it] = *(const bf16x8*)(D.v + (size_t)jk * D.rs + sc * 8); } }
}
template <int KIND, int NEXT> __device__ __forceinline__ void band_run(const Params& p, int layer, ALAS unsigned char* lds, bf16x8 (&sk)[8], bf16x8 (&sv)[8], bool pre) {
    constexpr int NTILE = KIND == BK_B ? 8 : 6, NTW = KIND == BK_B ? 5 : 3, W = KIND == BK_B ? 128 : 64, NH = KIND == BK_B ? 3 : 1;
    constexpr int NPF = 6;
    constexpr bool PREFETCH = KIND != BK_B;
    const int tid = tid_opaque(), wid = __builtin_amdgcn_readfirstlane(tid >> 6), lane = tid & 63, r32 = lane & 31, hi = lane >> 5;
    ALAS unsigned char* K_lds = lds; ALAS unsigned char* V_lds = lds + BL_V;
    ALAS float* wsf = (ALAS float*)(lds + BL_WS) + wid * 128; ALAS float* li_l = wsf; ALAS float* al_l = wsf + 32;
    ALAS bf16_t* stg = (ALAS bf16_t*)(lds + BL_STG) + wid * 1024;
    const int vb0 = (int)(uintptr_t)V_lds + v_rd_base(lane);
    const int sr = tid >> 3, sc = tid & 7;
    const float ninf = -__builtin_inff();
    const bf16_t* proj = (const bf16_t*)(p.ws + WS_PROJ); bf16_t* ym = (bf16_t*)(p.ws + WS_YMIX);
    BandU D; int k = 0; bool have = band_item<KIND>(p, 0, D);
#define BAND_LOADR(DD, I0, I1) do { _Pragma("unroll") for (int it = (I0); it < (I1); ++it) { int jk = (DD).Q0 - W + it * 64 + sr; jk = jk < 0 ? 0 : (jk >= (DD).L ? (DD).L - 1 : jk); \
        sk[it] = *(const bf16x8*)((DD).k + (size_t)jk * (DD).rs + sc * 8); sv[it] = *(const bf16x8*)((DD).v + (size_t)jk * (DD).rs + sc * 8); } } while (0)
    if (have) { if (!pre) BAND_LOADR(D, 0, NTILE); else BAND_LOADR(D, 6, NTILE); }
    else { if constexpr (NEXT >= 0) band_prefetch<NEXT>(p, sk, sv, tid); }
    while (have) {
#pragma unroll
        for (int it = 0; it < NTILE; ++it) { *(ALAS bf16x8*)(K_lds + it * BL_KT + sr * KP64 + sc * 16) = sk[it]; *(ALAS bf16x8*)(V_lds + it * VTB + v_st(sr, sc * 8)) = sv[it]; }
        const int jq = D.Q0 + wid * 32 + r32;
        const size_t tokl = D.tok0 + (size_t)D.d * jq;
        bf16x8 qr[4];
#pragma unroll
        for (int d0 = 0; d0 < 4; ++d0) qr[d0] = *(const bf16x8*)(D.q + (size_t)jq * D.rs + d0 * 16 + hi * 8);
        __syncthreads();
        const int lo_i = (-W > -jq) ? -W : -jq, hi_i = (W < D.L - 1 - jq) ? W : D.L - 1 - jq;
        const float midf = 0.5f * (float)(lo_i + hi_i), hwf = 0.5f * (float)(hi_i - lo_i);
#pragma unroll 1
        for (int hh = 0; hh < NH; ++hh) {
            const int hcur = D.h + hh; const float slope2 = (KIND == BK_B) ? slope_all(hcur) * LOG2E : D.slope2;
            float m_reg = -1e30f, l_reg = 0.f; f32x16 o[2]; o[0] = f32x16{}; o[1] = f32x16{};
#pragma unroll 1
            for (int jj = 0; jj < NTW; ++jj) { const int jt = (wid >> 1) + jj;
                f32x16 p0, p1; float alpha; bf16x8 pa[4], VF[4];
                band_qk(p0, p1, qr, K_lds + jt * BL_KT + r32 * KP64 + hi * 16);
                const int vbt = vb0 + jt * VTB;
                VF[0] = bv_frag<0>(vbt); VF[1] = bv_frag<1>(vbt); VF[2] = bv_frag<2>(vbt); VF[3] = bv_frag<3>(vbt); SBAR();
                const float relb = (float)(64 * jt - W - 32 * wid - r32 + 4 * hi);
                const int kt0 = D.Q0 - W + 64 * jt;
                const bool interior = (64 * jt >= 32 * wid + 31) && (64 * jt + 63 <= 2 * W + 32 * wid) && (kt0 >= 0) && (kt0 + 63 < D.L);
                asm volatile("s_nop 15\n\ts_nop 7" : "+v"(p0), "+v"(p1));
                const float nsl = -slope2;
                if (interior) { band_bias<0>(p0, p1, relb, nsl);
                } else { band_bias_mask<0>(p0, p1, relb, relb - midf, hwf, nsl, ninf); }
                partialSM(p0, p1, m_reg, alpha);
                ATT_RESC(alpha, al_l);
                finishSM(p0, p1, alpha, l_reg, pa[0], pa[1], pa[2], pa[3]); SBAR();
                BandPV<0>::run(o, VF, pa, vbt);
            }
            if (PREFETCH) { BandU Dn; if (band_item<KIND>(p, k + 1, Dn)) BAND_LOADR(Dn, 0, NPF); else if constexpr (NEXT >= 0) band_prefetch<NEXT>(p, sk, sv, tid); }
            u32x4 gpre[2][2], f1pre[2][2], f2pre[2][2]; float l1 = 0.f, l2 = 0.f;
            if (KIND == BK_A_MERGE) { l1 = ((const float*)(p.ws + WS_LSE1))[tokl * 4 + hcur]; l2 = ((const float*)(p.ws + WS_LSE2))[tokl * 4 + hcur]; }
#pragma unroll
            for (int i = 0; i < 2; ++i) { const size_t tok = D.tok0 + (size_t)D.d * (D.Q0 + wid * 32 + i * 16 + (lane >> 2));
#pragma unroll
                for (int d0 = 0; d0 < 2; ++d0) { const int col = d0 * 32 + (lane & 3) * 8;
                    if (KIND == BK_B) gpre[d0][i] = *(const u32x4*)(proj + tok * NP + C_GB + hcur * 64 + col);
                    if (KIND == BK_A_MERGE) { gpre[d0][i] = *(const u32x4*)(proj + tok * NP + C_GA + hcur * 64 + col);
                        f1pre[d0][i] = *(const u32x4*)((const bf16_t*)(p.ws + WS_OA1) + tok * 256 + hcur * 64 + col); f2pre[d0][i] = *(const u32x4*)((const bf16_t*)(p.ws + WS_OA2) + tok * 256 + hcur * 64 + col); } } }
            float mult;
            if (KIND == BK_B) { const float sk2 = p.sink[layer * 6 + hcur] * LOG2E, M = fmaxf(m_reg, sk2), e = __builtin_amdgcn_exp2f(m_reg - M), den = l_reg * e + __builtin_amdgcn_exp2f(sk2 - M); mult = e / den; }
            else mult = 1.f / l_reg;
            if (hi == 0) li_l[r32] = mult;
            if (KIND == BK_A_PART) { if (hi == 0) D.lsepart[tokl * 4 + hcur] = m_reg + __builtin_amdgcn_logf(l_reg); }
            if (KIND == BK_A_MERGE) { if (hi == 0) { const float l3 = m_reg + __builtin_amdgcn_logf(l_reg);
                    const float Mx = fmaxf(fmaxf(l1, l2), l3), e1 = __builtin_amdgcn_exp2f(l1 - Mx), e2 = __builtin_amdgcn_exp2f(l2 - Mx), e3 = __builtin_amdgcn_exp2f(l3 - Mx), inv = 1.f / (e1 + e2 + e3);
                    wsf[32 + r32] = e1 * inv; wsf[64 + r32] = e2 * inv; wsf[96 + r32] = e3 * inv; } }
            asm volatile("s_waitcnt lgkmcnt(0)" ::: "memory");
#pragma unroll
            for (int d0 = 0; d0 < 2; ++d0) {
#pragma unroll
                for (int r = 0; r < 16; ++r) stg[crow(r, hi) * 32 + r32] = (bf16_t)f2bf(o[d0][r] * li_l[crow(r, hi)]);
                asm volatile("s_waitcnt lgkmcnt(0)" ::: "memory");
#pragma unroll
                for (int i = 0; i < 2; ++i) { const int row = i * 16 + (lane >> 2), ch = lane & 3, col = d0 * 32 + ch * 8; const size_t tok = D.tok0 + (size_t)D.d * (D.Q0 + wid * 32 + row);
                    const u32x4 ov = *(const ALAS u32x4*)(stg + row * 32 + ch * 8);
                    if (KIND == BK_A_PART) { *(u32x4*)(D.opart + tok * 256 + hcur * 64 + col) = ov; }
                    else { float of[8], gf[8]; unpack8(ov, of);
                        if (KIND == BK_A_MERGE) { const float w1 = wsf[32 + row], w2 = wsf[64 + row], w3 = wsf[96 + row]; float f1[8], f2[8]; unpack8(f1pre[d0][i], f1); unpack8(f2pre[d0][i], f2);
#pragma unroll
                            for (int j = 0; j < 8; ++j) of[j] = w3 * of[j] + w1 * f1[j] + w2 * f2[j]; }
                        unpack8(gpre[d0][i], gf);
#pragma unroll
                        for (int j = 0; j < 8; ++j) of[j] *= silu_f(gf[j]);
                        *(u32x4*)(ym + tok * DM + (KIND == BK_B ? 256 : 0) + hcur * 64 + col) = pack8(of); } }
                asm volatile("s_waitcnt lgkmcnt(0)" ::: "memory"); }
            if (hh + 1 < NH) {
#pragma unroll
                for (int d0 = 0; d0 < 4; ++d0) qr[d0] = *(const bf16x8*)(D.q + (size_t)jq * D.rs + (hh + 1) * 64 + d0 * 16 + hi * 8); }
        }
        __syncthreads();
        ++k;
        have = band_item<KIND>(p, k, D); if (!PREFETCH && have) BAND_LOADR(D, 0, NTILE);
    }
#undef BAND_LOADR
}
#undef SBAR
}

constexpr int LDS_BYTES = 163840;
#define LAS __attribute__((address_space(3)))
__device__ __forceinline__ const bf16_t* w_in_t(const Params& p, int l) { return (const bf16_t*)(p.ws + WS_WIN) + (size_t)l * NP * DM; }
__device__ __forceinline__ const bf16_t* w_uq_t(const Params& p, int l) { return (const bf16_t*)(p.ws + WS_WUQ) + (size_t)l * 768 * 256; }
__device__ __forceinline__ const bf16_t* w_ukv_t(const Params& p, int l) { return (const bf16_t*)(p.ws + WS_WUKV) + (size_t)l * 768 * 256; }
__device__ __forceinline__ const bf16_t* w_o_t(const Params& p, int l) { return (const bf16_t*)(p.ws + WS_WO) + (size_t)l * DM * DM; }

__device__ __forceinline__ void ph_gemm1(const Params& p, int layer, LAS unsigned char* lds) {
    pg8::Gemm g{(const bf16_t*)(p.ws + WS_XB), w_in_t(p, layer), DM, DM, DM};
    pg8::StaticOrder S; S.init(T, NP, (int)gridDim.x, (int)blockIdx.x, WGM_GEMM1);
    typedef pg8::EpiWrap<EpProj, true> E_t; E_t E{EpProj{(bf16_t*)(p.ws + WS_PROJ)}, (float*)(p.ws + WS_PARTQ), (float*)(p.ws + WS_PARTKV)};
    pg8::gemm_phase<E_t, pg8::StaticOrder, true, true>(lds, g, S, E);
}
__device__ __forceinline__ void ph_up(const Params& p, int layer, LAS unsigned char* lds) {
    { pg8::Gemm g{(const bf16_t*)(p.ws + WS_PROJ) + C_CQ, w_uq_t(p, layer), NP, 256, 256};
      pg8::RangeOrder S; S.init(0, 384, 3, (int)gridDim.x, (int)blockIdx.x);
      typedef pg8::EpiWrap<EpQ, false, true> E_t; E_t E{EpQ{(bf16_t*)(p.ws + WS_QC), (const float*)(p.ws + WS_PARTQ)}, nullptr, nullptr};
      pg8::gemm_phase<E_t, pg8::RangeOrder, true, true>(lds, g, S, E); }
    { pg8::Gemm g{(const bf16_t*)(p.ws + WS_PROJ) + C_CKV, w_ukv_t(p, layer), NP, 256, 256};
      pg8::RangeOrder S; S.init(384, 384, 3, (int)gridDim.x, (int)blockIdx.x);
      typedef pg8::EpiWrap<EpKV, false, true> E_t; E_t E{EpKV{(bf16_t*)(p.ws + WS_KC), (bf16_t*)(p.ws + WS_VC), (const float*)(p.ws + WS_PARTKV)}, nullptr, nullptr};
      pg8::gemm_phase<E_t, pg8::RangeOrder, true, true>(lds, g, S, E); }
}
__device__ __forceinline__ void ph_out(const Params& p, int layer, LAS unsigned char* lds) {
    pg8::Gemm g{(const bf16_t*)(p.ws + WS_YMIX), w_o_t(p, layer), DM, DM, DM};
    pg8::StaticOrder S; S.init(T, DM, (int)gridDim.x, (int)blockIdx.x, WGM_OUT);
    typedef pg8::EpiWrap<EpY, false> E_t; E_t E{EpY{(bf16_t*)(p.ws + WS_Y)}, nullptr, nullptr};
    pg8::gemm_phase<E_t, pg8::StaticOrder, true, true>(lds, g, S, E);
}
#define XB_TMO      128
#define XB_XCNT(j)  (256  + 64 * (j))
#define XB_XSUB(j)  (1280 + 64 * (j))
#define XB_XGEN(j)  (2304 + 64 * (j))
#define XB_TOP      3328
#define XB_TOPGEN   3392
#define XCD_BAR_WORDS 3456
#define XB_SPIN_CAP (1u << 21)

__device__ __forceinline__ unsigned xb_ld(unsigned* p)              { return __hip_atomic_load(p, __ATOMIC_RELAXED, __HIP_MEMORY_SCOPE_AGENT); }
__device__ __forceinline__ unsigned xb_add(unsigned* p, unsigned v) { return __hip_atomic_fetch_add(p, v, __ATOMIC_RELAXED, __HIP_MEMORY_SCOPE_AGENT); }
__device__ __forceinline__ unsigned xb_xcc_id() { return (unsigned)__builtin_amdgcn_s_getreg((3 << 11) | 20) & 0xFu; }
#define XB_SPIN(cond, bar) do { unsigned _sp = 0; while (cond) { __builtin_amdgcn_s_sleep(1); \
    if ((++_sp & 255u) == 0u) { if (xb_ld(&(bar)[XB_TMO])) break; if (_sp > XB_SPIN_CAP) { atomicAdd(&(bar)[XB_TMO], 1u); break; } } } } while (0)

struct XcdBarrier {
    unsigned* bar; unsigned x;
    volatile LAS unsigned* st;
};

__device__ __forceinline__ XcdBarrier xcd_barrier_post(unsigned* bar, volatile LAS unsigned* st) {
    XcdBarrier b; b.bar = bar; b.x = xb_xcc_id(); b.st = st;
    if (threadIdx.x == 0) (void)xb_add(&bar[XB_XCNT(b.x)], 1u);
    return b;
}
__device__ __forceinline__ void xcd_barrier_complete(unsigned* bar, unsigned x, unsigned& nloc, unsigned& nx) {
    const unsigned G = gridDim.x * gridDim.y * gridDim.z;
    unsigned sum, cnt, mine, sp = 0u;
    for (;;) {
        sum = 0u; cnt = 0u; mine = 0u;
#pragma unroll
        for (unsigned j = 0; j < 16; ++j) { const unsigned c = xb_ld(&bar[XB_XCNT(j)]); sum += c; cnt += (c > 0u) ? 1u : 0u; mine = (j == x) ? c : mine; }
        if (sum == G) break;
        __builtin_amdgcn_s_sleep(1);
        if ((++sp & 255u) == 0u) { if (xb_ld(&bar[XB_TMO])) break; if (sp > XB_SPIN_CAP) { atomicAdd(&bar[XB_TMO], 1u); break; } }
    }
    nloc = mine > 0u ? mine : 1u; nx = cnt > 0u ? cnt : 1u;
}

__device__ __forceinline__ void xcd_barrier(const XcdBarrier& b) {
    asm volatile("s_waitcnt vmcnt(0)" ::: "memory");
    __syncthreads();
    if (threadIdx.x == 0) {
        unsigned* bar = b.bar;
        __builtin_amdgcn_s_waitcnt(0);
        unsigned nloc = b.st[0], nx = b.st[1];
        if (nloc == 0u) { xcd_barrier_complete(bar, b.x, nloc, nx); b.st[0] = nloc; b.st[1] = nx; }
        const unsigned old = xb_add(&bar[XB_XSUB(b.x)], 1u);
        const unsigned gen = old / nloc;
        if (old + 1u == (gen + 1u) * nloc) {
            __builtin_amdgcn_fence(__ATOMIC_RELEASE, "agent");
            asm volatile("s_waitcnt vmcnt(0)" ::: "memory");
            const unsigned og = xb_add(&bar[XB_TOP], 1u);
            const unsigned tg = og / nx;
            if (og + 1u == (tg + 1u) * nx) xb_add(&bar[XB_TOPGEN], 1u);
            else XB_SPIN(xb_ld(&bar[XB_TOPGEN]) == tg, bar);
            __builtin_amdgcn_fence(__ATOMIC_ACQUIRE, "agent");
            xb_add(&bar[XB_XGEN(b.x)], 1u);
            asm volatile("s_waitcnt vmcnt(0)" ::: "memory");
        } else {
            XB_SPIN(xb_ld(&bar[XB_XGEN(b.x)]) == gen, bar);
            __builtin_amdgcn_fence(__ATOMIC_ACQUIRE, "agent");
            asm volatile("s_waitcnt vmcnt(0)" ::: "memory");
        }
    }
    __syncthreads();
}

#ifndef MEGA
#define MEGA 1
#endif
#define REP_P0 1
#define REP_GEMM1 1
#define REP_P2 1
#define REP_P3 1
#define REP_UP 1
#define REP_A12 1
#define REP_C 1
#define REP_A3 1
#define REP_OUT 1
#define REP_SYNC 1
__global__ void __launch_bounds__(512, 2) mega_fwd(Params p) {
    extern __shared__ __attribute__((aligned(16))) unsigned char dlds[];
    cooperative_groups::grid_group grid = cooperative_groups::this_grid();
    LAS unsigned char* lds = (LAS unsigned char*)dlds;
    volatile LAS unsigned* bst = (volatile LAS unsigned*)(lds + LDS_BYTES - 64);
    if (threadIdx.x < 16) bst[threadIdx.x] = 0u;
    __syncthreads();
    (void)xcd_barrier_post((unsigned*)(p.ws + WS_CTL), bst);
    if (p.ws == nullptr) grid.sync();
#define GRID_SYNC() do { XcdBarrier b_; b_.bar = (unsigned*)(p.ws + WS_CTL); b_.x = xb_xcc_id(); b_.st = (volatile LAS unsigned*)((LAS unsigned char*)dlds + LDS_BYTES - 64); xcd_barrier(b_); } while (0)
#define GT_NG() const int tid_ = tid_opaque(), gt = blockIdx.x * 512 + tid_, ng = gridDim.x * 512, lane = tid_ & 63
    for (int rep = 0; rep < REP_P0; ++rep) {
    GT_NG();
    prologue_weights<512>(p, (float*)dlds, blockIdx.x, gridDim.x);
    prologue_rope(p, gt, ng);
    row_pass<0>(p.x, nullptr, nullptr, nullptr, nullptr, (bf16_t*)(p.ws + WS_XB), (float*)(p.ws + WS_RINV), gt >> 6, ng >> 6, lane); }
    for (int rep = 0; rep < REP_SYNC; ++rep) GRID_SYNC();
#define MEGA_LAYER(l) do { \
        for (int rep = 0; rep < REP_GEMM1; ++rep) ph_gemm1(p, l, lds); \
        for (int rep = 0; rep < REP_SYNC; ++rep) GRID_SYNC(); \
        for (int rep = 0; rep < REP_P2; ++rep) { \
        { GT_NG(); (void)lane; kr_rope_pass(p, gt, ng); } \
        for (int r2 = 0; r2 < REP_UP; ++r2) ph_up(p, l, lds); \
        { att::bf16x8 bsk_[8], bsv_[8]; att::band_run<att::BK_A_PART, att::BK_B>(p, l, lds, bsk_, bsv_, false); att::band_run<att::BK_B, -1>(p, l, lds, bsk_, bsv_, true); } } \
        for (int rep = 0; rep < REP_SYNC; ++rep) GRID_SYNC(); \
        for (int rep = 0; rep < REP_P3; ++rep) { \
        { const int G_ = gridDim.x, bx_ = blockIdx.x, vcu_ = (G_ % 8 == 0) ? (bx_ % 8) * (G_ / 8) + bx_ / 8 : bx_; \
          att::bf16x8 bsk_[8], bsv_[8]; att::attn_c_run(p, vcu_, G_, lds, bsk_, bsv_); att::band_run<att::BK_A_MERGE, -1>(p, l, lds, bsk_, bsv_, false); } } \
        for (int rep = 0; rep < REP_SYNC; ++rep) GRID_SYNC(); \
        for (int rep = 0; rep < REP_OUT; ++rep) ph_out(p, l, lds); \
        for (int rep = 0; rep < REP_SYNC; ++rep) GRID_SYNC(); \
        GT_NG(); \
        static_assert(DEPTH == 2, "the residual stream is carried from layer 0 to layer 1 as xb * rinv"); \
        if (l == 0) row_pass<1>(nullptr, (const bf16_t*)(p.ws + WS_XB), (const bf16_t*)(p.ws + WS_Y), p.post_norm, nullptr, (bf16_t*)(p.ws + WS_XB), (float*)(p.ws + WS_RINV), gt >> 6, ng >> 6, lane); \
        else row_pass<2>(nullptr, (const bf16_t*)(p.ws + WS_XB), (const bf16_t*)(p.ws + WS_Y), p.post_norm + l * DM, p.out, nullptr, (float*)(p.ws + WS_RINV), gt >> 6, ng >> 6, lane); \
    } while (0)
    MEGA_LAYER(0);
    for (int rep = 0; rep < REP_SYNC; ++rep) GRID_SYNC();
    MEGA_LAYER(1);
    static_assert(DEPTH == 2, "two layers, each its own copy of the layer body");
#undef MEGA_LAYER
}

extern "C" void kernel_launch(void* const* d_in, const int* in_sizes, int n_in, void* d_out, int out_size, void* d_ws, size_t ws_size, hipStream_t stream) {
    if (n_in != 11 || in_sizes[0] != T * DM || out_size != T * DM || ws_size < WS_END) { fprintf(stderr, "kernel_launch: shape/ws mismatch (ws %zu, need %zu)\n", ws_size, (size_t)WS_END); return; }
    Params p{};
    p.x = (const float*)d_in[0]; p.pos = (const int*)d_in[1]; p.pre_norm = (const float*)d_in[2]; p.w_in = (const float*)d_in[3]; p.q_norm = (const float*)d_in[4];
    p.kv_norm = (const float*)d_in[5]; p.w_uq = (const float*)d_in[6]; p.w_ukv = (const float*)d_in[7]; p.sink = (const float*)d_in[8]; p.w_o = (const float*)d_in[9];
    p.post_norm = (const float*)d_in[10]; p.out = (float*)d_out; p.ws = (unsigned char*)d_ws;
    unsigned char* ws = p.ws; (void)ws;
#if MEGA
    static int grid_blocks = 0;
    if (grid_blocks == 0) {
        int dev = 0, cus = 0, per_cu = 0;
        if (hipGetDevice(&dev) != hipSuccess || hipDeviceGetAttribute(&cus, hipDeviceAttributeMultiprocessorCount, dev) != hipSuccess) { fprintf(stderr, "kernel_launch: device query failed\n"); grid_blocks = -1; return; }
        if (hipFuncSetAttribute((const void*)mega_fwd, hipFuncAttributeMaxDynamicSharedMemorySize, LDS_BYTES) != hipSuccess) { fprintf(stderr, "kernel_launch: hipFuncSetAttribute failed\n"); grid_blocks = -1; return; }
        if (hipOccupancyMaxActiveBlocksPerMultiprocessor(&per_cu, (const void*)mega_fwd, 512, LDS_BYTES) != hipSuccess || per_cu < 1) { fprintf(stderr, "kernel_launch: occupancy query says %d blocks per CU\n", per_cu); (void)hipGetLastError(); per_cu = 1; }
        grid_blocks = cus * 1;
        fprintf(stderr, "kernel_launch: %d CUs, occupancy query %d per CU, grid %d\n", cus, per_cu, grid_blocks);
    }
    if (grid_blocks < 0) return;
    if (hipMemsetAsync((char*)d_ws + WS_CTL, 0, 65536, stream) != hipSuccess) { fprintf(stderr, "kernel_launch: memset failed\n"); return; }
    void* args[] = {(void*)&p};
    const hipError_t e = hipLaunchCooperativeKernel((const void*)mega_fwd, dim3(grid_blocks), dim3(512), args, LDS_BYTES, stream);
    if (e != hipSuccess) fprintf(stderr, "kernel_launch: cooperative launch failed: %s (grid %d)\n", hipGetErrorString(e), grid_blocks);
#endif
}
```

Baseline: 1.490 ms.

## Partition work by XCD with local barriers and overlap prologue passes

When the grid has 256 blocks and each XCD holds one contiguous group, the layer's phases are split so each XCD owns a contiguous eighth of the tokens. Grid-wide barriers become per-XCD barriers. The weight-prep prologue is software-pipelined with the initial RMSNorm and RoPE table passes. Band and up-projection stages are staggered per XCD, and the residual row pass prefetches with a flipped order to reuse data still in cache. The aim is less global barrier cost and better L2 locality, in exchange for considerable complexity and the risk that cross-XCD dependencies are missed once barriers are only local.

```diff
diff --git a/kernel.hip b/kernel.hip
--- a/kernel.hip
+++ b/kernel.hip
@@ -8,7 +8,7 @@
 constexpr int NBATCH = 8, SEQ = 4096, T = NBATCH * SEQ, DM = 1024, DIN = 2848, NP = 3072, DEPTH = 2;
 constexpr int C_QA = 0, C_KA = 256, C_VA = 512, C_GA = 768, C_QB = 1024, C_KB = 1408, C_VB = 1536, C_GB = 1664,
               C_CQ = 2048, C_CKV = 2304, C_KR = 2432, C_GC = 2464;
-constexpr int QC_LD = 576, KC_LD = 576, VC_LD = 384;
+constexpr int QC_LD = 576, KC_LD = 384, VC_LD = 384;
 constexpr float LOG2E = 1.4426950408889634f;
 constexpr float QS_AB = 0.125f * LOG2E;
 constexpr float QS_C = 0.10206207261596575f * LOG2E;
@@ -49,42 +49,133 @@
 constexpr size_t WS_OA2 = 400 * MiB;
 constexpr size_t WS_YMIX = 416 * MiB;
 constexpr size_t WS_Y = 96 * MiB;
-constexpr size_t WS_END = 480 * MiB;
-
+constexpr size_t WS_KR = 480 * MiB;
+constexpr size_t WS_END = 482 * MiB;
+
+__host__ __device__ __forceinline__ constexpr size_t y_off(size_t m) { return (m >> 12) * ((size_t)4096 * 3072) + (m & 4095) * (size_t)1024; }
 struct Params {
     const float* x; const int* pos; const float* pre_norm; const float* w_in; const float* q_norm; const float* kv_norm;
     const float* w_uq; const float* w_ukv; const float* sink; const float* w_o; const float* post_norm;
     float* out; unsigned char* ws;
 };
 
-template <int KIND, int NTH>
-__device__ __forceinline__ void prep_tile(const float* W, const float* g, bf16_t* WT, int K, int N, int ldk, int tile, float* lds) {
-    const int tid = threadIdx.x, ntn = (N + 63) / 64, kt = tile / ntn, nt = tile % ntn, k0 = kt * 64, n0 = nt * 64;
-    constexpr int RPI = NTH / 64;
-    for (int i = 0; i < 64 / RPI; ++i) { const int kk = i * RPI + (tid >> 6), nn = tid & 63, n = n0 + nn;
-        float v = 0.f; if (n < N) v = W[(size_t)(k0 + kk) * N + n] * (g ? g[k0 + kk] : 1.f);
-        lds[kk * 65 + nn] = v; }
-    __syncthreads();
-    for (int i = 0; i < 64 / RPI; ++i) { const int nn = i * RPI + (tid >> 6), kk = tid & 63, n = n0 + nn;
-        if (n < N) { int dst = n; float sc = 1.f;
+struct PTile { const float* W; const float* g; bf16_t* WT; int N, ldk, k0, n0, kind; };
+constexpr int TL_IN = 16 * 45, TL_UQ = 4 * 9, TL_UKV = 2 * 12, TL_O = 16 * 16, TL_LAYER = TL_IN + TL_UQ + TL_UKV + TL_O;
+__device__ __forceinline__ PTile ptile_desc(const Params& p, int it) {
+    const int l = it / TL_LAYER; int r = it % TL_LAYER; PTile t; int ntn;
+    if (r < TL_IN) { t.W = p.w_in + (size_t)l * DM * DIN; t.g = p.pre_norm + l * DM; t.WT = (bf16_t*)(p.ws + WS_WIN) + (size_t)l * NP * DM; t.N = DIN; t.ldk = DM; t.kind = 0; ntn = 45; }
+    else if ((r -= TL_IN) < TL_UQ) { t.W = p.w_uq + (size_t)l * 256 * 576; t.g = p.q_norm + l * 256; t.WT = (bf16_t*)(p.ws + WS_WUQ) + (size_t)l * 768 * 256; t.N = 576; t.ldk = 256; t.kind = 1; ntn = 9; }
+    else if ((r -= TL_UQ) < TL_UKV) { t.W = p.w_ukv + (size_t)l * 128 * 768; t.g = p.kv_norm + l * 128; t.WT = (bf16_t*)(p.ws + WS_WUKV) + (size_t)l * 768 * 256; t.N = 768; t.ldk = 256; t.kind = 2; ntn = 12; }
+    else { r -= TL_UKV; t.W = p.w_o + (size_t)l * DM * DM; t.g = nullptr; t.WT = (bf16_t*)(p.ws + WS_WO) + (size_t)l * DM * DM; t.N = DM; t.ldk = DM; t.kind = 3; ntn = 16; }
+    t.k0 = (r / ntn) * 64; t.n0 = (r % ntn) * 64; return t;
+}
+template <int NTH> __device__ __forceinline__ void ptile_load(const PTile& t, float (&v)[8]) {
+    const int tid = threadIdx.x; constexpr int RPI = NTH / 64; static_assert(64 / RPI == 8, "8 rows of the tile per thread");
+#pragma unroll
+    for (int i = 0; i < 8; ++i) { const int kk = i * RPI + (tid >> 6), n = t.n0 + (tid & 63);
+        v[i] = 0.f; if (n < t.N) v[i] = t.W[(size_t)(t.k0 + kk) * t.N + n] * (t.g ? t.g[t.k0 + kk] : 1.f); }
+}
+template <int KIND, int NTH> __device__ __forceinline__ void ptile_store(const PTile& t, const float* lds) {
+    const int tid = threadIdx.x; constexpr int RPI = NTH / 64;
+#pragma unroll
+    for (int i = 0; i < 64 / RPI; ++i) { const int nn = i * RPI + (tid >> 6), kk = tid & 63, n = t.n0 + nn;
+        if (n < t.N) { int dst = n; float sc = 1.f;
             if (KIND == 0) { if (n < 256 || (n >= C_QB && n < C_KB)) sc = QS_AB; if (n >= C_KR && n < C_GC) dst = C_KR + rope_perm(n - C_KR); }
             if (KIND == 1) { sc = QS_C; const int h = n / 96, w = n % 96; dst = h * 96 + (w < 64 ? w : 64 + rope_perm(w - 64)); }
             if (KIND == 2) { const int h = n / 128, w = n % 128; dst = (w < 64) ? h * 64 + w : 384 + h * 64 + (w - 64); }
-            WT[(size_t)dst * ldk + k0 + kk] = (bf16_t)f2bf(lds[kk * 65 + nn] * sc); } }
-    __syncthreads();
-}
-constexpr int TL_IN = 16 * 45, TL_UQ = 4 * 9, TL_UKV = 2 * 12, TL_O = 16 * 16, TL_LAYER = TL_IN + TL_UQ + TL_UKV + TL_O;
+            t.WT[(size_t)dst * t.ldk + t.k0 + kk] = (bf16_t)f2bf(lds[kk * 65 + nn] * sc); } }
+}
+__device__ __forceinline__ void prologue_rope_item(const Params& p, int i, int posv) {
+    const int f = i & 15;
+    const float freq = __builtin_amdgcn_exp2f(-(float)f * (13.287712379549449f / 16.f));
+    const float ang = (float)posv * freq;
+    double rev = (double)ang * 0.15915494309189535; rev -= __builtin_rint(rev);
+    const float rv = (float)rev;
+    ((float2*)(p.ws + WS_CS))[i] = make_float2(__builtin_amdgcn_cosf(rv), __builtin_amdgcn_sinf(rv));
+}
+__device__ __forceinline__ void prologue_rope(const Params& p, int gt, int ng) {
+    float2* cs = (float2*)(p.ws + WS_CS);
+    for (int i = gt; i < T * 16; i += ng) { const int t = i >> 4, f = i & 15;
+        const float freq = __builtin_amdgcn_exp2f(-(float)f * (13.287712379549449f / 16.f));
+        const float ang = (float)p.pos[t] * freq;
+        double rev = (double)ang * 0.15915494309189535; rev -= __builtin_rint(rev);
+        const float rv = (float)rev;
+        cs[i] = make_float2(__builtin_amdgcn_cosf(rv), __builtin_amdgcn_sinf(rv)); }
+}
+__device__ __forceinline__ float wave_sum(float v) {
+#pragma unroll
+    for (int o = 1; o < 64; o <<= 1) v += __shfl_xor(v, o);
+    return v;
+}
+template <int MODE>
+__device__ __forceinline__ void row_pass(const float* x, const bf16_t* xbin, const bf16_t* y, const float* g, float* out, bf16_t* xb, float* rinv, int gw, int ngw, int lane, int trip0 = 0, int ntrip = 1 << 30) {
+    constexpr int R = 2;
+    for (int m0 = gw + trip0 * R * ngw, tc = 0; m0 < T && tc < ntrip; m0 += R * ngw, ++tc) {
+        f32x4 v[R][4], w[R][4]; float ri[R];
+#pragma unroll
+        for (int rr = 0; rr < R; ++rr) { const int m = m0 + rr * ngw; if (m < T) {
+            if (MODE >= 1) { const u32x4* xr = (const u32x4*)(xbin + (size_t)m * DM) + lane; ri[rr] = rinv[m];
+#pragma unroll
+                for (int jj = 0; jj < 2; ++jj) { const u32x4 xx = xr[64 * jj]; v[rr][2 * jj] = (f32x4){__uint_as_float(xx.x << 16), __uint_as_float(xx.x & 0xffff0000u), __uint_as_float(xx.y << 16), __uint_as_float(xx.y & 0xffff0000u)};
+                    v[rr][2 * jj + 1] = (f32x4){__uint_as_float(xx.z << 16), __uint_as_float(xx.z & 0xffff0000u), __uint_as_float(xx.w << 16), __uint_as_float(xx.w & 0xffff0000u)}; } }
+            else { const f32x4* xr = (const f32x4*)(x + (size_t)m * DM) + lane;
+#pragma unroll
+                for (int j = 0; j < 4; ++j) v[rr][j] = xr[64 * j]; }
+            if (MODE >= 1) { const u32x4* yr = (const u32x4*)(y + (size_t)m * DM) + lane;
+#pragma unroll
+                for (int jj = 0; jj < 2; ++jj) { const u32x4 yy = yr[64 * jj]; w[rr][2 * jj] = (f32x4){__uint_as_float(yy.x << 16), __uint_as_float(yy.x & 0xffff0000u), __uint_as_float(yy.y << 16), __uint_as_float(yy.y & 0xffff0000u)};
+                    w[rr][2 * jj + 1] = (f32x4){__uint_as_float(yy.z << 16), __uint_as_float(yy.z & 0xffff0000u), __uint_as_float(yy.w << 16), __uint_as_float(yy.w & 0xffff0000u)}; } } } }
+#pragma unroll
+        for (int rr = 0; rr < R; ++rr) { const int m = m0 + rr * ngw; if (m < T) {
+            if (MODE >= 1) {
+#pragma unroll
+                for (int j = 0; j < 4; ++j) v[rr][j] = v[rr][j] * ri[rr]; }
+            if (MODE >= 1) { float s = 0.f;
+#pragma unroll
+                for (int j = 0; j < 4; ++j) s += (w[rr][j].x * w[rr][j].x + w[rr][j].y * w[rr][j].y) + (w[rr][j].z * w[rr][j].z + w[rr][j].w * w[rr][j].w);
+                const float rs = 1.f / sqrtf(wave_sum(s) * (1.f / DM) + RMS_EPS);
+#pragma unroll
+                for (int j = 0; j < 4; ++j) { const int c4 = (j >> 1) * 128 + lane * 2 + (j & 1);
+                    const f32x4 gg = ((const f32x4*)g)[c4]; v[rr][j] = v[rr][j] + w[rr][j] * rs * gg; if (MODE == 2) ((f32x4*)(out + (size_t)m * DM))[c4] = v[rr][j]; } }
+            if (MODE <= 1) { float s = 0.f;
+#pragma unroll
+                for (int j = 0; j < 4; ++j) s += (v[rr][j].x * v[rr][j].x + v[rr][j].y * v[rr][j].y) + (v[rr][j].z * v[rr][j].z + v[rr][j].w * v[rr][j].w);
+                const float ms = sqrtf(wave_sum(s) * (1.f / DM) + RMS_EPS), rs = 1.f / ms;
+                if (lane == 0) rinv[m] = ms;
+                if (MODE == 1) { u32x4* o16 = (u32x4*)(xb + (size_t)m * DM) + lane;
+#pragma unroll
+                    for (int jj = 0; jj < 2; ++jj) { u32x4 o; o.x = pk2(v[rr][2 * jj].x * rs, v[rr][2 * jj].y * rs); o.y = pk2(v[rr][2 * jj].z * rs, v[rr][2 * jj].w * rs); o.z = pk2(v[rr][2 * jj + 1].x * rs, v[rr][2 * jj + 1].y * rs); o.w = pk2(v[rr][2 * jj + 1].z * rs, v[rr][2 * jj + 1].w * rs); o16[64 * jj] = o; } }
+                else { u32x2* o8 = (u32x2*)(xb + (size_t)m * DM) + lane;
+#pragma unroll
+                    for (int j = 0; j < 4; ++j) { u32x2 o; o.x = pk2(v[rr][j].x * rs, v[rr][j].y * rs); o.y = pk2(v[rr][j].z * rs, v[rr][j].w * rs); o8[64 * j] = o; } } } } }
+    }
+}
 template <int NTH>
 __device__ __forceinline__ void prologue_weights(const Params& p, float* lds, int bid, int nblk) {
-    for (int it = bid; it < DEPTH * TL_LAYER; it += nblk) {
-        const int l = it / TL_LAYER; int r = it % TL_LAYER;
-        bf16_t* win = (bf16_t*)(p.ws + WS_WIN) + (size_t)l * NP * DM; bf16_t* wuq = (bf16_t*)(p.ws + WS_WUQ) + (size_t)l * 768 * 256;
-        bf16_t* wukv = (bf16_t*)(p.ws + WS_WUKV) + (size_t)l * 768 * 256; bf16_t* wo = (bf16_t*)(p.ws + WS_WO) + (size_t)l * DM * DM;
-        if (r < TL_IN) { prep_tile<0, NTH>(p.w_in + (size_t)l * DM * DIN, p.pre_norm + l * DM, win, DM, DIN, DM, r, lds); continue; } r -= TL_IN;
-        if (r < TL_UQ) { prep_tile<1, NTH>(p.w_uq + (size_t)l * 256 * 576, p.q_norm + l * 256, wuq, 256, 576, 256, r, lds); continue; } r -= TL_UQ;
-        if (r < TL_UKV) { prep_tile<2, NTH>(p.w_ukv + (size_t)l * 128 * 768, p.kv_norm + l * 128, wukv, 128, 768, 256, r, lds); continue; } r -= TL_UKV;
-        prep_tile<3, NTH>(p.w_o + (size_t)l * DM * DM, nullptr, wo, DM, DM, DM, r, lds);
-    }
+    constexpr int NTOT = DEPTH * TL_LAYER, RPI = NTH / 64; const int tid = threadIdx.x;
+    const int gw_ = (bid * NTH + tid) >> 6, ngw_ = (nblk * NTH) >> 6, lane_ = tid & 63; int trip = 0; const int NTRIP = (T + 2 * ngw_ - 1) / (2 * ngw_);
+#define PROLOGUE_ROW_TRIP() do { row_pass<0>(p.x, nullptr, nullptr, nullptr, nullptr, (bf16_t*)(p.ws + WS_XB), (float*)(p.ws + WS_RINV), gw_, ngw_, lane_, trip, 1); ++trip; } while (0)
+    int it = bid; PTile cur{}; float v[8]; int rope_i = bid * NTH + tid;
+    if (it < NTOT) { cur = ptile_desc(p, it); ptile_load<NTH>(cur, v); }
+    while (it < NTOT) {
+        const int itn = it + nblk; PTile nxt = cur; float vn[8];
+        if (itn < NTOT) nxt = ptile_desc(p, itn);
+        ptile_load<NTH>(nxt, vn);
+        const int rp_i_ = rope_i; int rp_pos_ = 0; if (rp_i_ < T * 16) { rp_pos_ = p.pos[rp_i_ >> 4]; rope_i += nblk * NTH; }
+        PROLOGUE_ROW_TRIP();
+        if (rp_i_ < T * 16) prologue_rope_item(p, rp_i_, rp_pos_);
+#pragma unroll
+        for (int i = 0; i < 8; ++i) lds[(i * RPI + (tid >> 6)) * 65 + (tid & 63)] = v[i];
+        __syncthreads();
+        if (cur.kind == 0) ptile_store<0, NTH>(cur, lds); else if (cur.kind == 1) ptile_store<1, NTH>(cur, lds); else if (cur.kind == 2) ptile_store<2, NTH>(cur, lds); else ptile_store<3, NTH>(cur, lds);
+        __syncthreads();
+        cur = nxt; it = itn;
+#pragma unroll
+        for (int i = 0; i < 8; ++i) v[i] = vn[i];
+    }
+    for (; trip < NTRIP; ) PROLOGUE_ROW_TRIP();
+    for (; rope_i < T * 16; rope_i += nblk * NTH) prologue_rope_item(p, rope_i, p.pos[rope_i >> 4]);
+#undef PROLOGUE_ROW_TRIP
     const int gt = bid * NTH + threadIdx.x, ng = nblk * NTH;
     for (int l = 0; l < DEPTH; ++l) {
         unsigned* a = (unsigned*)((bf16_t*)(p.ws + WS_WIN) + (size_t)l * NP * DM + (size_t)DIN * DM);
@@ -95,65 +186,58 @@
         for (int i = gt; i < 768 * 64; i += ng) { const int row = i / 64, cw = i % 64; c[row * 128 + 64 + cw] = 0u; }
     }
 }
-__device__ __forceinline__ void prologue_rope(const Params& p, int gt, int ng) {
-    float2* cs = (float2*)(p.ws + WS_CS);
-    for (int i = gt; i < T * 16; i += ng) { const int t = i >> 4, f = i & 15;
-        const float freq = __builtin_amdgcn_exp2f(-(float)f * (13.287712379549449f / 16.f));
-        const float ang = (float)p.pos[t] * freq;
-        double rev = (double)ang * 0.15915494309189535; rev -= __builtin_rint(rev);
-        const float rv = (float)rev;
-        cs[i] = make_float2(__builtin_amdgcn_cosf(rv), __builtin_amdgcn_sinf(rv)); }
-}
-__device__ __forceinline__ float wave_sum(float v) {
-#pragma unroll
-    for (int o = 1; o < 64; o <<= 1) v += __shfl_xor(v, o);
-    return v;
-}
 template <int MODE>
-__device__ __forceinline__ void row_pass(const float* x, const bf16_t* xbin, const bf16_t* y, const float* g, float* out, bf16_t* xb, float* rinv, int gw, int ngw, int lane) {
+__device__ __forceinline__ void row_pass_pf(const bf16_t* xbin, const bf16_t* y, const float* g, float* out, bf16_t* xb, float* rinv, int mbase, int gw, int ngw, int lane, int mend, int flip) {
     constexpr int R = 2;
-    for (int m0 = gw; m0 < T; m0 += R * ngw) {
-        f32x4 v[R][4], w[R][4]; float ri[R];
-#pragma unroll
-        for (int rr = 0; rr < R; ++rr) { const int m = m0 + rr * ngw; if (m < T) {
-            if (MODE >= 1) { const u32x2* xr = (const u32x2*)(xbin + (size_t)m * DM) + lane; ri[rr] = rinv[m];
-#pragma unroll
-                for (int j = 0; j < 4; ++j) { const u32x2 xx = xr[64 * j]; v[rr][j] = (f32x4){__uint_as_float(xx.x << 16), __uint_as_float(xx.x & 0xffff0000u), __uint_as_float(xx.y << 16), __uint_as_float(xx.y & 0xffff0000u)}; } }
-            else { const f32x4* xr = (const f32x4*)(x + (size_t)m * DM) + lane;
-#pragma unroll
-                for (int j = 0; j < 4; ++j) v[rr][j] = xr[64 * j]; }
-            if (MODE >= 1) { const u32x2* yr = (const u32x2*)(y + (size_t)m * DM) + lane;
-#pragma unroll
-                for (int j = 0; j < 4; ++j) { const u32x2 yy = yr[64 * j]; w[rr][j] = (f32x4){__uint_as_float(yy.x << 16), __uint_as_float(yy.x & 0xffff0000u), __uint_as_float(yy.y << 16), __uint_as_float(yy.y & 0xffff0000u)}; } } } }
-#pragma unroll
-        for (int rr = 0; rr < R; ++rr) { const int m = m0 + rr * ngw; if (m < T) {
-            if (MODE >= 1) {
-#pragma unroll
-                for (int j = 0; j < 4; ++j) v[rr][j] = v[rr][j] * ri[rr]; }
-            if (MODE >= 1) { float s = 0.f;
-#pragma unroll
-                for (int j = 0; j < 4; ++j) s += (w[rr][j].x * w[rr][j].x + w[rr][j].y * w[rr][j].y) + (w[rr][j].z * w[rr][j].z + w[rr][j].w * w[rr][j].w);
-                const float rs = 1.f / sqrtf(wave_sum(s) * (1.f / DM) + RMS_EPS);
-#pragma unroll
-                for (int j = 0; j < 4; ++j) { const f32x4 gg = ((const f32x4*)g)[lane + 64 * j]; v[rr][j] = v[rr][j] + w[rr][j] * rs * gg; if (MODE == 2) ((f32x4*)(out + (size_t)m * DM))[lane + 64 * j] = v[rr][j]; } }
-            if (MODE <= 1) { float s = 0.f;
-#pragma unroll
-                for (int j = 0; j < 4; ++j) s += (v[rr][j].x * v[rr][j].x + v[rr][j].y * v[rr][j].y) + (v[rr][j].z * v[rr][j].z + v[rr][j].w * v[rr][j].w);
-                const float ms = sqrtf(wave_sum(s) * (1.f / DM) + RMS_EPS), rs = 1.f / ms;
+    u32x4 nx[R][2], ny[R][2]; float nri[R];
+#define RP_LOAD(M0) do { _Pragma("unroll") for (int rr = 0; rr < R; ++rr) { int m_ = (M0) + rr; m_ = m_ < mend ? m_ : mend - 1; m_ = flip >= 0 ? flip - m_ : m_;     \
+        const u32x4* xr_ = (const u32x4*)(xbin + (size_t)m_ * DM) + lane; const u32x4* yr_ = (const u32x4*)(y + y_off((size_t)m_)) + lane; \
+        nx[rr][0] = xr_[0]; nx[rr][1] = xr_[64]; ny[rr][0] = yr_[0]; ny[rr][1] = yr_[64]; nri[rr] = rinv[m_]; } } while (0)
+#define RP_CVT(D, S) do { D[0] = (f32x4){__uint_as_float(S.x << 16), __uint_as_float(S.x & 0xffff0000u), __uint_as_float(S.y << 16), __uint_as_float(S.y & 0xffff0000u)}; \
+        D[1] = (f32x4){__uint_as_float(S.z << 16), __uint_as_float(S.z & 0xffff0000u), __uint_as_float(S.w << 16), __uint_as_float(S.w & 0xffff0000u)}; } while (0)
+    f32x4 gg[4];
+#pragma unroll
+    for (int j = 0; j < 4; ++j) gg[j] = ((const f32x4*)g)[(j >> 1) * 128 + lane * 2 + (j & 1)];
+    RP_LOAD(mbase + gw * R);
+    for (int m0 = mbase + gw * R; m0 < mend; m0 += R * ngw) {
+        u32x4 cx[R][2], cy[R][2]; float ri[R];
+#pragma unroll
+        for (int rr = 0; rr < R; ++rr) { cx[rr][0] = nx[rr][0]; cx[rr][1] = nx[rr][1]; cy[rr][0] = ny[rr][0]; cy[rr][1] = ny[rr][1]; ri[rr] = nri[rr]; }
+        RP_LOAD(m0 + R * ngw);
+#pragma unroll
+        for (int rr = 0; rr < R; ++rr) { const int ml_ = m0 + rr; const int m = flip >= 0 ? flip - ml_ : ml_; if (ml_ < mend) {
+            f32x4 v[4], w[4]; RP_CVT((&v[0]), cx[rr][0]); RP_CVT((&v[2]), cx[rr][1]); RP_CVT((&w[0]), cy[rr][0]); RP_CVT((&w[2]), cy[rr][1]);
+            float s = 0.f;
+#pragma unroll
+            for (int j = 0; j < 4; ++j) s += (w[j].x * w[j].x + w[j].y * w[j].y) + (w[j].z * w[j].z + w[j].w * w[j].w);
+            const float rsy = 1.f / sqrtf(wave_sum(s) * (1.f / DM) + RMS_EPS);
+#pragma unroll
+            for (int j = 0; j < 4; ++j) { v[j] = v[j] * ri[rr] + w[j] * rsy * gg[j]; if (MODE == 2) ((f32x4*)(out + (size_t)m * DM))[(j >> 1) * 128 + lane * 2 + (j & 1)] = v[j]; }
+            if (MODE == 1) { float s2 = 0.f;
+#pragma unroll
+                for (int j = 0; j < 4; ++j) s2 += (v[j].x * v[j].x + v[j].y * v[j].y) + (v[j].z * v[j].z + v[j].w * v[j].w);
+                const float ms = sqrtf(wave_sum(s2) * (1.f / DM) + RMS_EPS), rs = 1.f / ms;
                 if (lane == 0) rinv[m] = ms;
-                u32x2* o8 = (u32x2*)(xb + (size_t)m * DM) + lane;
-#pragma unroll
-                for (int j = 0; j < 4; ++j) { u32x2 o; o.x = pk2(v[rr][j].x * rs, v[rr][j].y * rs); o.y = pk2(v[rr][j].z * rs, v[rr][j].w * rs); o8[64 * j] = o; } } } }
-    }
-}
-__device__ __forceinline__ void kr_rope_pass(const Params& p, int gt, int ng) {
+                u32x4* o16 = (u32x4*)(xb + (size_t)m * DM) + lane;
+#pragma unroll
+                for (int jj = 0; jj < 2; ++jj) { u32x4 o; o.x = pk2(v[2 * jj].x * rs, v[2 * jj].y * rs); o.y = pk2(v[2 * jj].z * rs, v[2 * jj].w * rs); o.z = pk2(v[2 * jj + 1].x * rs, v[2 * jj + 1].y * rs); o.w = pk2(v[2 * jj + 1].z * rs, v[2 * jj + 1].w * rs); o16[64 * jj] = o; } } } }
+    }
+#undef RP_LOAD
+#undef RP_CVT
+}
+__device__ __forceinline__ void kr_rope_pass(const Params& p, int gt, int ng, int iend) {
     const bf16_t* proj = (const bf16_t*)(p.ws + WS_PROJ); bf16_t* kc = (bf16_t*)(p.ws + WS_KC); const float2* cs = (const float2*)(p.ws + WS_CS);
-    for (int i = gt; i < T * 16; i += ng) { const int t = i >> 4, f = i & 15;
-        const unsigned w = *(const unsigned*)(proj + (size_t)t * NP + C_KR + 2 * f);
-        const float t1 = bf2f((bf16_t)(w & 0xffffu)), t2 = bf2f((bf16_t)(w >> 16)); const float2 c = cs[i];
-        const unsigned o = pk2(t1 * c.x - t2 * c.y, t1 * c.y + t2 * c.x);
-#pragma unroll
-        for (int h = 0; h < 6; ++h) *(unsigned*)(kc + (size_t)t * KC_LD + h * 96 + 64 + 2 * f) = o; }
+    constexpr int U = 4;
+    for (int i0 = gt; i0 < iend; i0 += U * ng) {
+        unsigned w[U]; float2 c[U];
+#pragma unroll
+        for (int k = 0; k < U; ++k) { const int i = i0 + k * ng; if (i < iend) { w[k] = *(const unsigned*)(proj + (size_t)(i >> 4) * NP + C_KR + 2 * (i & 15)); c[k] = cs[i]; } }
+#pragma unroll
+        for (int k = 0; k < U; ++k) { const int i = i0 + k * ng; if (i < iend) { const int t = i >> 4, f = i & 15;
+            const float t1 = bf2f((bf16_t)(w[k] & 0xffffu)), t2 = bf2f((bf16_t)(w[k] >> 16));
+            const unsigned o = pk2(t1 * c[k].x - t2 * c[k].y, t1 * c[k].y + t2 * c[k].x);
+            *(unsigned*)((bf16_t*)(p.ws + WS_KR) + (size_t)t * 32 + 2 * f) = o; (void)kc; } }
+    }
 }
 
 struct EpProj { bf16_t* O;
@@ -169,11 +253,11 @@
     __device__ __forceinline__ float rowscale(int row) const { const f32x4 pp = *(const f32x4*)(part + (size_t)row * 4); return 1.f / sqrtf(((pp.x + pp.y) + (pp.z + pp.w)) * (1.f / 128.f) + RMS_EPS); }
     __device__ __forceinline__ void apply8s(int row, int col, const float* v, float rs) const {
         u32x4 w; w.x = pk2(v[0] * rs, v[1] * rs); w.y = pk2(v[2] * rs, v[3] * rs); w.z = pk2(v[4] * rs, v[5] * rs); w.w = pk2(v[6] * rs, v[7] * rs);
-        if (col < 384) { const int h = col >> 6; *(u32x4*)(Kc + (size_t)row * KC_LD + h * 96 + (col & 63)) = w; }
+        if (col < 384) { const int h = col >> 6; *(u32x4*)(Kc + (size_t)row * KC_LD + h * 64 + (col & 63)) = w; }
         else *(u32x4*)(Vc + (size_t)row * VC_LD + (col - 384)) = w; } };
 struct EpY { bf16_t* O;
     __device__ __forceinline__ void apply8(int row, int col, const float* v) const {
-        u32x4 w; w.x = pk2(v[0], v[1]); w.y = pk2(v[2], v[3]); w.z = pk2(v[4], v[5]); w.w = pk2(v[6], v[7]); *(u32x4*)(O + (size_t)row * DM + col) = w; } };
+        u32x4 w; w.x = pk2(v[0], v[1]); w.y = pk2(v[2], v[3]); w.z = pk2(v[4], v[5]); w.w = pk2(v[6], v[7]); *(u32x4*)(O + y_off((size_t)row) + col) = w; } };
 struct EpF32 { float* O;
     __device__ __forceinline__ void apply8(int row, int col, const float* v) const {
         f32x4* o = (f32x4*)(O + (size_t)row * DM + col); o[0] = (f32x4){v[0], v[1], v[2], v[3]}; o[1] = (f32x4){v[4], v[5], v[6], v[7]}; } };
@@ -201,9 +285,9 @@
     __device__ __forceinline__ void done(const Unit&) const {}
 };
 struct RangeOrder {
-    int lo, cnt, nN, G, c, i0;
+    int lo, cnt, nN, G, c, i0, pm0 = 0;
     __device__ void init(int lo_, int cnt_, int nN_, int G_, int c_) { lo = lo_; cnt = cnt_; nN = nN_; G = G_; c = c_; i0 = (c >= lo) ? 0 : (lo - c + G - 1) / G; }
-    __device__ bool next(int i, Unit& u) const { const int Lg = (i0 + i) * G + c - lo; if (Lg >= cnt) return false; u.pm = Lg / nN; u.pn = Lg % nN; return true; }
+    __device__ bool next(int i, Unit& u) const { const int Lg = (i0 + i) * G + c - lo; if (Lg >= cnt) return false; u.pm = pm0 + Lg / nN; u.pn = Lg % nN; return true; }
     __device__ __forceinline__ void a_ready(const Unit&) const {}
     __device__ __forceinline__ void done(const Unit&) const {}
 };
@@ -516,20 +600,35 @@
         return (bf16x8){l[0], l[1], l[2], l[3], h[0], h[1], h[2], h[3]}; }
     else { constexpr int f = F - 16, sub = f / 12, g = f % 12, d0 = g >> 1, half = g & 1; return *(const ALAS bf16x8*)(Kb + (sub * 64 + half * 32) * KP96 + d0 * 32); }
 }
+struct C2NoStage { template <int I> __device__ __forceinline__ void at() {} };
+struct C2Stage { bf16x8 &skA, &skB, &skR, &svA, &svB; ALAS unsigned char* kd; ALAS unsigned char* kd2; ALAS unsigned char* vd; const bf16_t* ks; const bf16_t* ks2; const bf16_t* vs;
+    template <int I> __device__ __forceinline__ void at() {
+        if constexpr (I == 1) *(ALAS bf16x8*)(kd) = skA;
+        if constexpr (I == 3) *(ALAS bf16x8*)(kd + 64 * KP96) = skB;
+        if constexpr (I == 5) *(ALAS bf16x8*)(kd2) = skR;
+        if constexpr (I == 7) *(ALAS bf16x8*)(vd) = svA;
+        if constexpr (I == 9) *(ALAS bf16x8*)(vd + VTB) = svB;
+        if constexpr (I == 13) skA = *(const bf16x8*)(ks);
+        if constexpr (I == 16) skB = *(const bf16x8*)(ks + (size_t)64 * KC_LD);
+        if constexpr (I == 19) skR = *(const bf16x8*)(ks2);
+        if constexpr (I == 22) svA = *(const bf16x8*)(vs);
+        if constexpr (I == 25) svB = *(const bf16x8*)(vs + (size_t)64 * VC_LD);
+    } };
 template <int I> struct C2MSeg {
-    static __device__ __forceinline__ void run(f32x16* o, f32x16 (&p)[4], bf16x8 (&F)[4], const bf16x8 (&pa)[8], const bf16x8* qr, const f32x16& negm, int vb, const ALAS unsigned char* Kb) {
+    template <class ST> static __device__ __forceinline__ void run(f32x16* o, f32x16 (&p)[4], bf16x8 (&F)[4], const bf16x8 (&pa)[8], const bf16x8* qr, const f32x16& negm, int vb, const ALAS unsigned char* Kb, ST& st) {
         if constexpr (I < 16) { constexpr int sub = I >> 3, f = I & 7; o[f & 1] = __builtin_amdgcn_mfma_f32_32x32x16_bf16(pa[sub * 4 + (f >> 1)], F[I & 3], o[f & 1], 0, 0, 0); }
         else { constexpr int f = I - 16, sub = f / 12, g = f % 12, d0 = g >> 1, half = g & 1, idx = sub * 2 + half;
             if constexpr (d0 == 0) p[idx] = __builtin_amdgcn_mfma_f32_32x32x16_bf16(F[I & 3], qr[0], negm, 0, 0, 0); else p[idx] = __builtin_amdgcn_mfma_f32_32x32x16_bf16(F[I & 3], qr[d0], p[idx], 0, 0, 0); }
         if constexpr (I + 4 < 40) F[I & 3] = c2_frag<I + 4>(vb, Kb);
+        st.template at<I>();
         SBAR();
-        if constexpr (I + 1 < 40) C2MSeg<I + 1>::run(o, p, F, pa, qr, negm, vb, Kb);
+        if constexpr (I + 1 < 40) C2MSeg<I + 1>::run(o, p, F, pa, qr, negm, vb, Kb, st);
     }
 };
-__device__ __forceinline__ void c2_mseg(f32x16* o, f32x16 (&p)[4], const bf16x8 (&pa)[8], const bf16x8* qr, const f32x16& negm, int vb, const ALAS unsigned char* Kb) {
+template <class ST> __device__ __forceinline__ void c2_mseg(f32x16* o, f32x16 (&p)[4], const bf16x8 (&pa)[8], const bf16x8* qr, const f32x16& negm, int vb, const ALAS unsigned char* Kb, ST& st) {
     bf16x8 F[4]; SBAR();
     F[0] = c2_frag<0>(vb, Kb); F[1] = c2_frag<1>(vb, Kb); F[2] = c2_frag<2>(vb, Kb); F[3] = c2_frag<3>(vb, Kb); SBAR();
-    C2MSeg<0>::run(o, p, F, pa, qr, negm, vb, Kb);
+    C2MSeg<0>::run(o, p, F, pa, qr, negm, vb, Kb, st);
 }
 __device__ __forceinline__ float rowmax64(const f32x16 (&p)[4]) {
     float pmax = p[0][0];
@@ -574,11 +673,9 @@
         { u32x4 w = {cvtpk(p[i][0], p[i][1]), cvtpk(p[i][2], p[i][3]), cvtpk(p[i][4], p[i][5]), cvtpk(p[i][6], p[i][7])}; pa[2 * i] = __builtin_bit_cast(bf16x8, w); }
         { u32x4 w = {cvtpk(p[i][8], p[i][9]), cvtpk(p[i][10], p[i][11]), cvtpk(p[i][12], p[i][13]), cvtpk(p[i][14], p[i][15])}; pa[2 * i + 1] = __builtin_bit_cast(bf16x8, w); } }
 }
-enum { BK_A_PART = 0, BK_A_MERGE = 1, BK_B = 2 };
-template <int KIND> __device__ __forceinline__ void band_prefetch(const Params& p, bf16x8 (&sk)[8], bf16x8 (&sv)[8], int tid);
-__device__ __forceinline__ void attn_c_run(const Params& p, int u0, int G, ALAS unsigned char* lds, bf16x8 (&bsk)[8], bf16x8 (&bsv)[8]) {
+__device__ __forceinline__ void attn_c_run(const Params& p, int u0, int G, int uend, ALAS unsigned char* lds) {
     const int tid = tid_opaque(), wid = __builtin_amdgcn_readfirstlane(tid >> 6), lane = tid & 63, r32 = lane & 31, hi = lane >> 5;
-    if (u0 >= 768) return;
+    if (u0 >= uend) return;
     const bf16_t* qc = (const bf16_t*)(p.ws + WS_QC);
     ALAS unsigned char* K_lds = lds + C_LDS_K; ALAS unsigned char* V_lds = lds + C_LDS_V;
     ALAS float* wsf = (ALAS float*)(lds + C_LDS_WS) + wid * 64; ALAS float* li_l = wsf; ALAS float* al_l = wsf + 32;
@@ -589,9 +686,9 @@
     const ALAS unsigned char* Kb0 = K_lds + r32 * KP96 + hi * 16;
     bf16x8 skA, skB, skR, svA, svB, qr[6];
 #define C_UNIT_PTRS(U, KS_, KS2_, VS_, QROW_) do { const int b_ = (U) / 96, h_ = ((U) >> 4) % 6, qb_ = (U) & 15; \
-        const bf16_t* kc_ = (const bf16_t*)(p.ws + WS_KC) + (size_t)b_ * SEQ * KC_LD + h_ * 96; const bf16_t* vc_ = (const bf16_t*)(p.ws + WS_VC) + (size_t)b_ * SEQ * VC_LD + h_ * 64; \
-        KS_ = kc_ + (size_t)sr * KC_LD + sc * 8; KS2_ = kc_ + (size_t)sr2 * KC_LD + sc2 * 8; VS_ = vc_ + (size_t)sr * VC_LD + sc * 8; QROW_ = (size_t)b_ * SEQ + qb_ * 256 + wid * 32; } while (0)
-#define C_SLOAD(t) do { skA = *(const bf16x8*)(ksrc + (size_t)(t) * 128 * KC_LD); skB = *(const bf16x8*)(ksrc + ((size_t)(t) * 128 + 64) * KC_LD); skR = *(const bf16x8*)(ksrc2 + (size_t)(t) * 128 * KC_LD); \
+        const bf16_t* kc_ = (const bf16_t*)(p.ws + WS_KC) + (size_t)b_ * SEQ * KC_LD + h_ * 64; const bf16_t* vc_ = (const bf16_t*)(p.ws + WS_VC) + (size_t)b_ * SEQ * VC_LD + h_ * 64; \
+        KS_ = kc_ + (size_t)sr * KC_LD + sc * 8; KS2_ = (const bf16_t*)(p.ws + WS_KR) + ((size_t)b_ * SEQ + sr2) * 32 + (sc2 - 8) * 8; VS_ = vc_ + (size_t)sr * VC_LD + sc * 8; QROW_ = (size_t)b_ * SEQ + qb_ * 256 + wid * 32; } while (0)
+#define C_SLOAD(t) do { skA = *(const bf16x8*)(ksrc + (size_t)(t) * 128 * KC_LD); skB = *(const bf16x8*)(ksrc + ((size_t)(t) * 128 + 64) * KC_LD); skR = *(const bf16x8*)(ksrc2 + (size_t)(t) * 128 * 32); \
         svA = *(const bf16x8*)(vsrc + (size_t)(t) * 128 * VC_LD); svB = *(const bf16x8*)(vsrc + ((size_t)(t) * 128 + 64) * VC_LD); } while (0)
     const bf16_t* ksrc; const bf16_t* ksrc2; const bf16_t* vsrc; size_t qrow0; int u = u0;
     C_UNIT_PTRS(u, ksrc, ksrc2, vsrc, qrow0);
@@ -615,8 +712,10 @@
 #define C_VROT() do { const int t_ = v_prev; v_prev = v_cur; v_cur = v_next; v_next = t_; } while (0)
 #define C_STAGE(T, KSN) do { if ((T) + 1 < NT) { C_SWRITE(KSN, v_next); if ((T) + 2 < NT) C_SLOAD((T) + 2); } } while (0)
 #define C_STEP(T, KS) do { \
-        C_STAGE(T, 1 - (KS)); \
-        c2_mseg(o, pp, pa, qr, negm, vb0 + v_prev * C2_VB, Kb0 + (KS) * C2_KB); \
+        const int tl_ = ((T) + 2 < NT) ? (T) + 2 : NT - 1;     \
+        C2Stage st_{skA, skB, skR, svA, svB, K_lds + (1 - (KS)) * C2_KB + kdst, K_lds + (1 - (KS)) * C2_KB + kdst2, V_lds + v_next * C2_VB + vdst, \
+                    ksrc + (size_t)tl_ * 128 * KC_LD, ksrc2 + (size_t)tl_ * 128 * 32, vsrc + (size_t)tl_ * 128 * VC_LD}; \
+        c2_mseg(o, pp, pa, qr, negm, vb0 + v_prev * C2_VB, Kb0 + (KS) * C2_KB, st_); \
         C_HBAR(); \
         partialSM4_rel(pp, m_reg, negm, alpha); ATT_RESC(alpha, al_l); finishSM4_pack(pp, alpha, l_reg, pa); \
         C_HBAR(); C_VROT(); } while (0)
@@ -629,10 +728,10 @@
     C_HBAR(); C_VROT();
     for (int t = 1; t + 1 < NT; t += 2) { C_STEP(t, 1); C_STEP(t + 1, 0); }
     const int un = u + G; const bf16_t* nks; const bf16_t* nks2; const bf16_t* nvs; size_t nqrow = 0;
-    if (un < 768) { C_UNIT_PTRS(un, nks, nks2, nvs, nqrow);
+    if (un < uend) { C_UNIT_PTRS(un, nks, nks2, nvs, nqrow);
         skA = *(const bf16x8*)(nks); skB = *(const bf16x8*)(nks + (size_t)64 * KC_LD); skR = *(const bf16x8*)(nks2); svA = *(const bf16x8*)(nvs); svB = *(const bf16x8*)(nvs + (size_t)64 * VC_LD); }
-    c2_mseg(o, pp, pa, qr, negm, vb0 + v_prev * C2_VB, Kb0 + C2_KB);
-    if (un < 768) {
+    { C2NoStage ns_; c2_mseg(o, pp, pa, qr, negm, vb0 + v_prev * C2_VB, Kb0 + C2_KB, ns_); }
+    if (un < uend) {
 #pragma unroll
         for (int d0 = 0; d0 < 6; ++d0) qr[d0] = *(const bf16x8*)(qc + (nqrow + r32) * QC_LD + ((un >> 4) % 6) * 96 + d0 * 16 + hi * 8); }
     C_HBAR();
@@ -663,7 +762,7 @@
         for (int j = 0; j < 8; ++j) of[j] *= silu_f(gf[j]);
         *(u32x4*)(ym + tok * DM + 640 + h * 64 + ch * 8) = pack8(of); }
     __syncthreads();
-    if (un >= 768) break;
+    if (un >= uend) break;
     u = un; ksrc = nks; ksrc2 = nks2; vsrc = nvs; qrow0 = nqrow;
   }
 #undef C_UNIT_PTRS
@@ -693,6 +792,53 @@
         if constexpr (I + 4 < 8) F[I & 3] = bv_frag<I + 4>(vb);
         SBAR();
         if constexpr (I + 1 < 8) BandPV<I + 1>::run(o, F, pa, vb); } };
+template <int F> __device__ __forceinline__ bf16x8 bq_frag3(const ALAS unsigned char* Kb) { constexpr int t = F >> 3, f = F & 7, d0 = f >> 1, half = f & 1; return *(const ALAS bf16x8*)(Kb + t * (64 * KP64) + half * 32 * KP64 + d0 * 32); }
+template <int F> __device__ __forceinline__ bf16x8 bv_frag3(int vb) { constexpr int t = F >> 3, f = F & 7, d0 = f & 1, ks = f >> 1; const s16x4 l = tr_read<t * VTB + v_rd_off(d0, ks, 0)>(vb), h = tr_read<t * VTB + v_rd_off(d0, ks, 1)>(vb); return (bf16x8){l[0], l[1], l[2], l[3], h[0], h[1], h[2], h[3]}; }
+template <int I> struct BandQK3 { static __device__ __forceinline__ void run(f32x16 (&P)[3][2], bf16x8 (&F)[4], const bf16x8* qr, const ALAS unsigned char* Kb) {
+        constexpr int t = I >> 3, f = I & 7, d0 = f >> 1, half = f & 1;
+        if constexpr (d0 == 0) P[t][half] = __builtin_amdgcn_mfma_f32_32x32x16_bf16(F[I & 3], qr[0], f32x16{}, 0, 0, 0); else P[t][half] = __builtin_amdgcn_mfma_f32_32x32x16_bf16(F[I & 3], qr[d0], P[t][half], 0, 0, 0);
+        if constexpr (I + 4 < 24) F[I & 3] = bq_frag3<I + 4>(Kb);
+        SBAR();
+        if constexpr (I + 1 < 24) BandQK3<I + 1>::run(P, F, qr, Kb); } };
+__device__ __forceinline__ void band_qk3(f32x16 (&P)[3][2], const bf16x8* qr, const ALAS unsigned char* Kb) {
+    bf16x8 F[4]; SBAR(); F[0] = bq_frag3<0>(Kb); F[1] = bq_frag3<1>(Kb); F[2] = bq_frag3<2>(Kb); F[3] = bq_frag3<3>(Kb); SBAR();
+    BandQK3<0>::run(P, F, qr, Kb);
+}
+template <int I> struct BandPV3 { static __device__ __forceinline__ void run(f32x16* o, bf16x8 (&F)[4], const bf16x8 (&pa)[3][4], int vb) {
+        constexpr int t = I >> 3, f = I & 7;
+        if constexpr (I < 2) o[f & 1] = __builtin_amdgcn_mfma_f32_32x32x16_bf16(pa[t][f >> 1], F[I & 3], f32x16{}, 0, 0, 0); else o[f & 1] = __builtin_amdgcn_mfma_f32_32x32x16_bf16(pa[t][f >> 1], F[I & 3], o[f & 1], 0, 0, 0);
+        if constexpr (I + 4 < 24) F[I & 3] = bv_frag3<I + 4>(vb);
+        SBAR();
+        if constexpr (I + 1 < 24) BandPV3<I + 1>::run(o, F, pa, vb); } };
+__device__ __forceinline__ void band_softmax3(f32x16 (&P)[3][2], float& m_reg, float& l_reg, bf16x8 (&pa)[3][4]) {
+    float mx[3];
+#pragma unroll
+    for (int t = 0; t < 3; ++t) { mx[t] = P[t][0][0];
+#pragma unroll
+        for (int r = 1; r < 16; ++r) mx[t] = fmaxf(mx[t], P[t][0][r]);
+#pragma unroll
+        for (int r = 0; r < 16; ++r) mx[t] = fmaxf(mx[t], P[t][1][r]); }
+    float pmax = fmaxf(fmaxf(mx[0], mx[1]), mx[2]);
+    { auto rr = __builtin_amdgcn_permlane32_swap(__float_as_uint(pmax), __float_as_uint(pmax), false, false); pmax = fmaxf(__uint_as_float(rr[0]), __uint_as_float(rr[1])); }
+    m_reg = pmax;
+    float ps[3];
+#pragma unroll
+    for (int t = 0; t < 3; ++t) { ps[t] = 0.f;
+#pragma unroll
+        for (int h = 0; h < 2; ++h)
+#pragma unroll
+            for (int r = 0; r < 16; ++r) { P[t][h][r] = __builtin_amdgcn_exp2f(P[t][h][r] - pmax); ps[t] += P[t][h][r]; } }
+    float psum = (ps[0] + ps[1]) + ps[2];
+    { auto rr = __builtin_amdgcn_permlane32_swap(__float_as_uint(psum), __float_as_uint(psum), false, false); psum = __uint_as_float(rr[0]) + __uint_as_float(rr[1]); }
+    l_reg = psum;
+#define ATT_PK4(PP, BASE, OUT) do { unsigned a0 = cvtpk(PP[BASE + 0], PP[BASE + 1]), a1 = cvtpk(PP[BASE + 2], PP[BASE + 3]); \
+    unsigned b0 = cvtpk(PP[BASE + 4], PP[BASE + 5]), b1 = cvtpk(PP[BASE + 6], PP[BASE + 7]); \
+    auto r0 = __builtin_amdgcn_permlane32_swap(a0, b0, false, false); auto r1 = __builtin_amdgcn_permlane32_swap(a1, b1, false, false); \
+    u32x4 w = {r0[0], r1[0], r0[1], r1[1]}; OUT = __builtin_bit_cast(bf16x8, w); } while (0)
+#pragma unroll
+    for (int t = 0; t < 3; ++t) { ATT_PK4(P[t][0], 0, pa[t][0]); ATT_PK4(P[t][0], 8, pa[t][1]); ATT_PK4(P[t][1], 0, pa[t][2]); ATT_PK4(P[t][1], 8, pa[t][3]); }
+#undef ATT_PK4
+}
 template <int C> __device__ __forceinline__ float add_const(float a) { float r; asm("v_add_f32_e32 %0, %2, %1" : "=v"(r) : "v"(a), "n"(__builtin_bit_cast(int, (float)C))); return r; }
 __device__ __forceinline__ float fma_abs(float a, float b_abs, float c) { float r; asm("v_fma_f32 %0, %1, |%2|, %3" : "=v"(r) : "v"(a), "v"(b_abs), "v"(c)); return r; }
 template <int R> __device__ __forceinline__ void band_bias(f32x16& p0, f32x16& p1, float relb, float nsl) {
@@ -700,12 +846,20 @@
     p0[R] = fma_abs(nsl, add_const<C>(relb), p0[R]); p1[R] = fma_abs(nsl, add_const<C + 32>(relb), p1[R]);
     if constexpr (R + 1 < 16) band_bias<R + 1>(p0, p1, relb, nsl);
 }
+template <int R, int W> __device__ __forceinline__ void band_bias_maskc(f32x16& p0, f32x16& p1, float relb, float nsl, float ninf) {
+    constexpr int C = (R & 3) + 8 * (R >> 2);
+    const float r0 = add_const<C>(relb), r1 = add_const<C + 32>(relb);
+    const float v0 = fma_abs(nsl, r0, p0[R]), v1 = fma_abs(nsl, r1, p1[R]);
+    p0[R] = (__builtin_fabsf(r0) <= (float)W) ? v0 : ninf; p1[R] = (__builtin_fabsf(r1) <= (float)W) ? v1 : ninf;
+    if constexpr (R + 1 < 16) band_bias_maskc<R + 1, W>(p0, p1, relb, nsl, ninf);
+}
 template <int R> __device__ __forceinline__ void band_bias_mask(f32x16& p0, f32x16& p1, float relb, float relbm, float hwf, float nsl, float ninf) {
     constexpr int C = (R & 3) + 8 * (R >> 2);
     const float v0 = fma_abs(nsl, add_const<C>(relb), p0[R]), v1 = fma_abs(nsl, add_const<C + 32>(relb), p1[R]);
     p0[R] = (__builtin_fabsf(add_const<C>(relbm)) <= hwf) ? v0 : ninf; p1[R] = (__builtin_fabsf(add_const<C + 32>(relbm)) <= hwf) ? v1 : ninf;
     if constexpr (R + 1 < 16) band_bias_mask<R + 1>(p0, p1, relb, relbm, hwf, nsl, ninf);
 }
+enum { BK_A_PART = 0, BK_A_MERGE = 1, BK_B = 2 };
 struct BandU { const bf16_t* q; const bf16_t* k; const bf16_t* v; bf16_t* opart; float* lsepart; size_t rs, tok0; int d, Q0, L, h; float slope2; };
 constexpr int BL_KT = 64 * KP64, BL_V = 8 * BL_KT, BL_WS = BL_V + 8 * VTB, BL_STG = BL_WS + 8 * 512, BL_END = BL_STG + 8 * 2048;
 __device__ __forceinline__ void band_make_a(const Params& p, int pat, int u, BandU& D) {
@@ -721,20 +875,14 @@
     D.q = proj + C_QB + g * 192; D.k = proj + C_KB + g * 64; D.v = proj + C_VB + g * 64; D.rs = NP; D.tok0 = (size_t)b * SEQ; D.d = 1; D.Q0 = 256 * nb; D.L = SEQ; D.h = g * 3; D.slope2 = 0.f; D.opart = nullptr; D.lsepart = nullptr;
 }
 template <int KIND> __device__ __forceinline__ bool band_item(const Params& p, int k, BandU& D) {
-    const int G = gridDim.x, bx = blockIdx.x, c = (G % 8 == 0) ? (bx % 8) * (G / 8) + bx / 8 : bx;
-    const int nA = c < 512 ? (512 - c + G - 1) / G : 0, nB = c < 256 ? (256 - c + G - 1) / G : 0;
-    if (KIND == BK_A_PART) { if (k >= 2 * nA) return false; if (k < nA) band_make_a(p, 0, c + k * G, D); else band_make_a(p, 1, c + (k - nA) * G, D); return true; }
-    if (KIND == BK_A_MERGE) { if (k >= nA) return false; band_make_a(p, 2, c + k * G, D); return true; }
-    if (k >= nB) return false; band_make_b(p, c + k * G, D); return true;
-}
-template <int KIND> __device__ __forceinline__ void band_prefetch(const Params& p, bf16x8 (&sk)[8], bf16x8 (&sv)[8], int tid) {
-    constexpr int W = KIND == BK_B ? 128 : 64; const int sr = tid >> 3, sc = tid & 7; BandU D;
-    if (band_item<KIND>(p, 0, D)) {
-#pragma unroll
-        for (int it = 0; it < 6; ++it) { int jk = D.Q0 - W + it * 64 + sr; jk = jk < 0 ? 0 : (jk >= D.L ? D.L - 1 : jk);
-            sk[it] = *(const bf16x8*)(D.k + (size_t)jk * D.rs + sc * 8); sv[it] = *(const bf16x8*)(D.v + (size_t)jk * D.rs + sc * 8); } }
-}
-template <int KIND, int NEXT> __device__ __forceinline__ void band_run(const Params& p, int layer, ALAS unsigned char* lds, bf16x8 (&sk)[8], bf16x8 (&sv)[8], bool pre) {
+    int G = gridDim.x, bx = blockIdx.x, c = (G % 8 == 0) ? (bx % 8) * (G / 8) + bx / 8 : bx, baseA = 0, baseB = 0, totA = 512, totB = 256;
+    if (G == 256) { baseA = 64 * (bx % 8); baseB = 32 * (bx % 8); totA = 64; totB = 32; c = bx / 8; G = 32; }
+    const int nA = c < totA ? (totA - c + G - 1) / G : 0, nB = c < totB ? (totB - c + G - 1) / G : 0;
+    if (KIND == BK_A_PART) { if (k >= 2 * nA) return false; if (k < nA) band_make_a(p, 0, baseA + c + k * G, D); else band_make_a(p, 1, baseA + c + (k - nA) * G, D); return true; }
+    if (KIND == BK_A_MERGE) { if (k >= nA) return false; band_make_a(p, 2, baseA + c + k * G, D); return true; }
+    if (k >= nB) return false; band_make_b(p, baseB + c + k * G, D); return true;
+}
+template <int KIND> __device__ __forceinline__ void band_run(const Params& p, int layer, ALAS unsigned char* lds) {
     constexpr int NTILE = KIND == BK_B ? 8 : 6, NTW = KIND == BK_B ? 5 : 3, W = KIND == BK_B ? 128 : 64, NH = KIND == BK_B ? 3 : 1;
     constexpr int NPF = 6;
     constexpr bool PREFETCH = KIND != BK_B;
@@ -747,11 +895,12 @@
     const float ninf = -__builtin_inff();
     const bf16_t* proj = (const bf16_t*)(p.ws + WS_PROJ); bf16_t* ym = (bf16_t*)(p.ws + WS_YMIX);
     BandU D; int k = 0; bool have = band_item<KIND>(p, 0, D);
+    bf16x8 sk[NTILE], sv[NTILE];
 #define BAND_LOADR(DD, I0, I1) do { _Pragma("unroll") for (int it = (I0); it < (I1); ++it) { int jk = (DD).Q0 - W + it * 64 + sr; jk = jk < 0 ? 0 : (jk >= (DD).L ? (DD).L - 1 : jk); \
         sk[it] = *(const bf16x8*)((DD).k + (size_t)jk * (DD).rs + sc * 8); sv[it] = *(const bf16x8*)((DD).v + (size_t)jk * (DD).rs + sc * 8); } } while (0)
-    if (have) { if (!pre) BAND_LOADR(D, 0, NTILE); else BAND_LOADR(D, 6, NTILE); }
-    else { if constexpr (NEXT >= 0) band_prefetch<NEXT>(p, sk, sv, tid); }
+    if (have) BAND_LOADR(D, 0, PREFETCH ? NPF : NTILE);
     while (have) {
+        if (PREFETCH) BAND_LOADR(D, NPF, NTILE);
 #pragma unroll
         for (int it = 0; it < NTILE; ++it) { *(ALAS bf16x8*)(K_lds + it * BL_KT + sr * KP64 + sc * 16) = sk[it]; *(ALAS bf16x8*)(V_lds + it * VTB + v_st(sr, sc * 8)) = sv[it]; }
         const int jq = D.Q0 + wid * 32 + r32;
@@ -762,10 +911,37 @@
         __syncthreads();
         const int lo_i = (-W > -jq) ? -W : -jq, hi_i = (W < D.L - 1 - jq) ? W : D.L - 1 - jq;
         const float midf = 0.5f * (float)(lo_i + hi_i), hwf = 0.5f * (float)(hi_i - lo_i);
+        const bool centered = (D.Q0 - W >= 0) && (D.Q0 + 255 + W < D.L);
 #pragma unroll 1
         for (int hh = 0; hh < NH; ++hh) {
             const int hcur = D.h + hh; const float slope2 = (KIND == BK_B) ? slope_all(hcur) * LOG2E : D.slope2;
             float m_reg = -1e30f, l_reg = 0.f; f32x16 o[2]; o[0] = f32x16{}; o[1] = f32x16{};
+            u32x4 gpre[2][2], f1pre[2][2], f2pre[2][2]; float l1 = 0.f, l2 = 0.f; bf16x8 qn[4];
+            if constexpr (KIND == BK_B) {
+#pragma unroll
+                for (int i = 0; i < 2; ++i) { const size_t tok = D.tok0 + (size_t)D.d * (D.Q0 + wid * 32 + i * 16 + (lane >> 2));
+#pragma unroll
+                    for (int d0 = 0; d0 < 2; ++d0) gpre[d0][i] = *(const u32x4*)(proj + tok * NP + C_GB + hcur * 64 + d0 * 32 + (lane & 3) * 8); }
+                const int hn = (hh + 1 < NH) ? hh + 1 : hh;
+#pragma unroll
+                for (int d0 = 0; d0 < 4; ++d0) qn[d0] = *(const bf16x8*)(D.q + (size_t)jq * D.rs + hn * 64 + d0 * 16 + hi * 8); }
+            if constexpr (NH == 1) {
+                const int jt0 = wid >> 1; f32x16 P[3][2]; bf16x8 pa3[3][4];
+                band_qk3(P, qr, K_lds + jt0 * BL_KT + r32 * KP64 + hi * 16);
+                asm volatile("s_nop 15\n\ts_nop 7" : "+v"(P[0][0]), "+v"(P[0][1]), "+v"(P[1][0]), "+v"(P[1][1]), "+v"(P[2][0]), "+v"(P[2][1]));
+                const float nsl = -slope2;
+#pragma unroll
+                for (int jj = 0; jj < 3; ++jj) { const int jt = jt0 + jj;
+                    const float relb = (float)(64 * jt - W - 32 * wid - r32 + 4 * hi);
+                    const int kt0 = D.Q0 - W + 64 * jt;
+                    const bool interior = (64 * jt >= 32 * wid + 31) && (64 * jt + 63 <= 2 * W + 32 * wid) && (kt0 >= 0) && (kt0 + 63 < D.L);
+                    if (interior) { band_bias<0>(P[jj][0], P[jj][1], relb, nsl);
+                    } else if (centered) { band_bias_maskc<0, W>(P[jj][0], P[jj][1], relb, nsl, ninf);
+                    } else { band_bias_mask<0>(P[jj][0], P[jj][1], relb, relb - midf, hwf, nsl, ninf); } }
+                band_softmax3(P, m_reg, l_reg, pa3);
+                { const int vbt = vb0 + jt0 * VTB; bf16x8 VF[4]; SBAR(); VF[0] = bv_frag3<0>(vbt); VF[1] = bv_frag3<1>(vbt); VF[2] = bv_frag3<2>(vbt); VF[3] = bv_frag3<3>(vbt); SBAR();
+                  BandPV3<0>::run(o, VF, pa3, vbt); }
+            } else
 #pragma unroll 1
             for (int jj = 0; jj < NTW; ++jj) { const int jt = (wid >> 1) + jj;
                 f32x16 p0, p1; float alpha; bf16x8 pa[4], VF[4];
@@ -778,20 +954,19 @@
                 asm volatile("s_nop 15\n\ts_nop 7" : "+v"(p0), "+v"(p1));
                 const float nsl = -slope2;
                 if (interior) { band_bias<0>(p0, p1, relb, nsl);
+                } else if (centered) { band_bias_maskc<0, W>(p0, p1, relb, nsl, ninf);
                 } else { band_bias_mask<0>(p0, p1, relb, relb - midf, hwf, nsl, ninf); }
                 partialSM(p0, p1, m_reg, alpha);
                 ATT_RESC(alpha, al_l);
                 finishSM(p0, p1, alpha, l_reg, pa[0], pa[1], pa[2], pa[3]); SBAR();
                 BandPV<0>::run(o, VF, pa, vbt);
             }
-            if (PREFETCH) { BandU Dn; if (band_item<KIND>(p, k + 1, Dn)) BAND_LOADR(Dn, 0, NPF); else if constexpr (NEXT >= 0) band_prefetch<NEXT>(p, sk, sv, tid); }
-            u32x4 gpre[2][2], f1pre[2][2], f2pre[2][2]; float l1 = 0.f, l2 = 0.f;
+            if (PREFETCH) { BandU Dn; if (band_item<KIND>(p, k + 1, Dn)) BAND_LOADR(Dn, 0, NPF); }
             if (KIND == BK_A_MERGE) { l1 = ((const float*)(p.ws + WS_LSE1))[tokl * 4 + hcur]; l2 = ((const float*)(p.ws + WS_LSE2))[tokl * 4 + hcur]; }
 #pragma unroll
             for (int i = 0; i < 2; ++i) { const size_t tok = D.tok0 + (size_t)D.d * (D.Q0 + wid * 32 + i * 16 + (lane >> 2));
 #pragma unroll
                 for (int d0 = 0; d0 < 2; ++d0) { const int col = d0 * 32 + (lane & 3) * 8;
-                    if (KIND == BK_B) gpre[d0][i] = *(const u32x4*)(proj + tok * NP + C_GB + hcur * 64 + col);
                     if (KIND == BK_A_MERGE) { gpre[d0][i] = *(const u32x4*)(proj + tok * NP + C_GA + hcur * 64 + col);
                         f1pre[d0][i] = *(const u32x4*)((const bf16_t*)(p.ws + WS_OA1) + tok * 256 + hcur * 64 + col); f2pre[d0][i] = *(const u32x4*)((const bf16_t*)(p.ws + WS_OA2) + tok * 256 + hcur * 64 + col); } } }
             float mult;
@@ -821,9 +996,9 @@
                         for (int j = 0; j < 8; ++j) of[j] *= silu_f(gf[j]);
                         *(u32x4*)(ym + tok * DM + (KIND == BK_B ? 256 : 0) + hcur * 64 + col) = pack8(of); } }
                 asm volatile("s_waitcnt lgkmcnt(0)" ::: "memory"); }
-            if (hh + 1 < NH) {
-#pragma unroll
-                for (int d0 = 0; d0 < 4; ++d0) qr[d0] = *(const bf16x8*)(D.q + (size_t)jq * D.rs + (hh + 1) * 64 + d0 * 16 + hi * 8); }
+            if constexpr (KIND == BK_B) {
+#pragma unroll
+                for (int d0 = 0; d0 < 4; ++d0) qr[d0] = qn[d0]; }
         }
         __syncthreads();
         ++k;
@@ -847,13 +1022,13 @@
     typedef pg8::EpiWrap<EpProj, true> E_t; E_t E{EpProj{(bf16_t*)(p.ws + WS_PROJ)}, (float*)(p.ws + WS_PARTQ), (float*)(p.ws + WS_PARTKV)};
     pg8::gemm_phase<E_t, pg8::StaticOrder, true, true>(lds, g, S, E);
 }
-__device__ __forceinline__ void ph_up(const Params& p, int layer, LAS unsigned char* lds) {
+__device__ __forceinline__ void ph_up(const Params& p, int layer, LAS unsigned char* lds, bool bmap) {
     { pg8::Gemm g{(const bf16_t*)(p.ws + WS_PROJ) + C_CQ, w_uq_t(p, layer), NP, 256, 256};
-      pg8::RangeOrder S; S.init(0, 384, 3, (int)gridDim.x, (int)blockIdx.x);
+      pg8::RangeOrder S; if (bmap) { S.init(0, 48, 3, (int)gridDim.x / 8, (int)blockIdx.x / 8); S.pm0 = 16 * ((int)blockIdx.x % 8); } else S.init(0, 384, 3, (int)gridDim.x, (int)blockIdx.x);
       typedef pg8::EpiWrap<EpQ, false, true> E_t; E_t E{EpQ{(bf16_t*)(p.ws + WS_QC), (const float*)(p.ws + WS_PARTQ)}, nullptr, nullptr};
       pg8::gemm_phase<E_t, pg8::RangeOrder, true, true>(lds, g, S, E); }
     { pg8::Gemm g{(const bf16_t*)(p.ws + WS_PROJ) + C_CKV, w_ukv_t(p, layer), NP, 256, 256};
-      pg8::RangeOrder S; S.init(384, 384, 3, (int)gridDim.x, (int)blockIdx.x);
+      pg8::RangeOrder S; if (bmap) { S.init(48, 48, 3, (int)gridDim.x / 8, (int)blockIdx.x / 8); S.pm0 = 16 * ((int)blockIdx.x % 8); } else S.init(384, 384, 3, (int)gridDim.x, (int)blockIdx.x);
       typedef pg8::EpiWrap<EpKV, false, true> E_t; E_t E{EpKV{(bf16_t*)(p.ws + WS_KC), (bf16_t*)(p.ws + WS_VC), (const float*)(p.ws + WS_PARTKV)}, nullptr, nullptr};
       pg8::gemm_phase<E_t, pg8::RangeOrder, true, true>(lds, g, S, E); }
 }
@@ -952,36 +1127,63 @@
     if (threadIdx.x < 16) bst[threadIdx.x] = 0u;
     __syncthreads();
     (void)xcd_barrier_post((unsigned*)(p.ws + WS_CTL), bst);
+    const bool bmap = (gridDim.x == 256);
+    if (bmap && threadIdx.x == 0) __hip_atomic_store((unsigned*)(p.ws + WS_CTL) + 12288 + blockIdx.x, xb_xcc_id() + 1u, __ATOMIC_RELAXED, __HIP_MEMORY_SCOPE_AGENT);
     if (p.ws == nullptr) grid.sync();
 #define GRID_SYNC() do { XcdBarrier b_; b_.bar = (unsigned*)(p.ws + WS_CTL); b_.x = xb_xcc_id(); b_.st = (volatile LAS unsigned*)((LAS unsigned char*)dlds + LDS_BYTES - 64); xcd_barrier(b_); } while (0)
 #define GT_NG() const int tid_ = tid_opaque(), gt = blockIdx.x * 512 + tid_, ng = gridDim.x * 512, lane = tid_ & 63
+#define LOCAL_SYNC() do { if (!*(volatile LAS unsigned*)((LAS unsigned char*)dlds + LDS_BYTES - 64 + 8)) { GRID_SYNC(); } else { \
+        asm volatile("s_waitcnt vmcnt(0)" ::: "memory"); __syncthreads(); \
+        if (threadIdx.x == 0) { unsigned* bar_ = (unsigned*)(p.ws + WS_CTL); const unsigned x_ = xb_xcc_id(), nloc_ = *(volatile LAS unsigned*)((LAS unsigned char*)dlds + LDS_BYTES - 64); \
+            __builtin_amdgcn_s_waitcnt(0); \
+            const unsigned old_ = xb_add(&bar_[XB_XSUB(x_)], 1u), gen_ = old_ / nloc_; \
+            if (old_ + 1u == (gen_ + 1u) * nloc_) (void)xb_add(&bar_[XB_XGEN(x_)], 1u); else XB_SPIN(xb_ld(&bar_[XB_XGEN(x_)]) == gen_, bar_); \
+            __builtin_amdgcn_fence(__ATOMIC_ACQUIRE, "agent"); asm volatile("s_waitcnt vmcnt(0)" ::: "memory"); } \
+        __syncthreads(); } } while (0)
     for (int rep = 0; rep < REP_P0; ++rep) {
     GT_NG();
     prologue_weights<512>(p, (float*)dlds, blockIdx.x, gridDim.x);
-    prologue_rope(p, gt, ng);
-    row_pass<0>(p.x, nullptr, nullptr, nullptr, nullptr, (bf16_t*)(p.ws + WS_XB), (float*)(p.ws + WS_RINV), gt >> 6, ng >> 6, lane); }
+    (void)gt; (void)ng;
+    (void)lane; }
     for (int rep = 0; rep < REP_SYNC; ++rep) GRID_SYNC();
+    {
+      bool ok_ = bmap;
+      if (bmap && threadIdx.x < 256) { const unsigned* arr_ = (const unsigned*)(p.ws + WS_CTL) + 12288; const unsigned v_ = xb_ld((unsigned*)&arr_[threadIdx.x]), h_ = xb_ld((unsigned*)&arr_[threadIdx.x % 8u]);
+          ok_ = (v_ == h_) && (v_ != 0u);
+          if (threadIdx.x < 8) { for (unsigned j = 0; j < 8; ++j) if (j != threadIdx.x && xb_ld((unsigned*)&arr_[j]) == v_) ok_ = false; } }
+      volatile LAS unsigned* okw_ = (volatile LAS unsigned*)((LAS unsigned char*)dlds + LDS_BYTES - 64 + 12);
+      if (threadIdx.x == 0) *okw_ = 1u; __syncthreads(); if (!ok_) *okw_ = 0u; __syncthreads(); const unsigned all_ = *okw_;
+      if (threadIdx.x == 0) *(volatile LAS unsigned*)((LAS unsigned char*)dlds + LDS_BYTES - 64 + 8) = (all_ && *(volatile LAS unsigned*)((LAS unsigned char*)dlds + LDS_BYTES - 64) == gridDim.x / 8u) ? 1u : 0u;
+      __syncthreads(); }
 #define MEGA_LAYER(l) do { \
         for (int rep = 0; rep < REP_GEMM1; ++rep) ph_gemm1(p, l, lds); \
-        for (int rep = 0; rep < REP_SYNC; ++rep) GRID_SYNC(); \
+        for (int rep = 0; rep < REP_SYNC; ++rep) LOCAL_SYNC(); \
         for (int rep = 0; rep < REP_P2; ++rep) { \
-        { GT_NG(); (void)lane; kr_rope_pass(p, gt, ng); } \
-        for (int r2 = 0; r2 < REP_UP; ++r2) ph_up(p, l, lds); \
-        { att::bf16x8 bsk_[8], bsv_[8]; att::band_run<att::BK_A_PART, att::BK_B>(p, l, lds, bsk_, bsv_, false); att::band_run<att::BK_B, -1>(p, l, lds, bsk_, bsv_, true); } } \
-        for (int rep = 0; rep < REP_SYNC; ++rep) GRID_SYNC(); \
+          \
+        const int xg_ = bmap ? (int)(blockIdx.x % 8) : 0, ox_ = xg_ % 6, ord2_ = ox_ == 0 ? 0x012 : ox_ == 1 ? 0x021 : ox_ == 2 ? 0x102 : ox_ == 3 ? 0x201 : ox_ == 4 ? 0x120 : 0x210;     \
+        _Pragma("unroll 1") for (int st_ = 0; st_ < 3; ++st_) { const int w_ = (ord2_ >> (4 * st_)) & 15; \
+            if (st_ == 1) { GT_NG(); (void)lane; if (bmap) kr_rope_pass(p, (int)(blockIdx.x % 8) * (T / 8) * 16 + (int)(blockIdx.x / 8) * 512 + tid_, (int)(gridDim.x / 8) * 512, ((int)(blockIdx.x % 8) + 1) * (T / 8) * 16); else kr_rope_pass(p, gt, ng, T * 16); }     \
+            if (w_ == 0) { for (int r2 = 0; r2 < REP_UP; ++r2) ph_up(p, l, lds, bmap); } \
+            else if (w_ == 1) att::band_run<att::BK_A_PART>(p, l, lds); \
+            else att::band_run<att::BK_B>(p, l, lds); } } \
+        for (int rep = 0; rep < REP_SYNC; ++rep) LOCAL_SYNC(); \
         for (int rep = 0; rep < REP_P3; ++rep) { \
-        { const int G_ = gridDim.x, bx_ = blockIdx.x, vcu_ = (G_ % 8 == 0) ? (bx_ % 8) * (G_ / 8) + bx_ / 8 : bx_; \
-          att::bf16x8 bsk_[8], bsv_[8]; att::attn_c_run(p, vcu_, G_, lds, bsk_, bsv_); att::band_run<att::BK_A_MERGE, -1>(p, l, lds, bsk_, bsv_, false); } } \
-        for (int rep = 0; rep < REP_SYNC; ++rep) GRID_SYNC(); \
+        const bool merge_first_ = bmap && (((blockIdx.x % 8) & 2) != 0);     \
+        _Pragma("unroll 1") for (int st_ = 0; st_ < 2; ++st_) { \
+            if ((st_ == 0) == merge_first_) att::band_run<att::BK_A_MERGE>(p, l, lds); \
+            else { const int G_ = gridDim.x, bx_ = blockIdx.x, vcu_ = (G_ % 8 == 0) ? (bx_ % 8) * (G_ / 8) + bx_ / 8 : bx_; \
+                   att::attn_c_run(p, bmap ? 96 * (bx_ % 8) + bx_ / 8 : vcu_, bmap ? G_ / 8 : G_, bmap ? 96 * (bx_ % 8) + 96 : 768, lds); } } } \
+        for (int rep = 0; rep < REP_SYNC; ++rep) LOCAL_SYNC(); \
         for (int rep = 0; rep < REP_OUT; ++rep) ph_out(p, l, lds); \
-        for (int rep = 0; rep < REP_SYNC; ++rep) GRID_SYNC(); \
+        for (int rep = 0; rep < REP_SYNC; ++rep) LOCAL_SYNC(); \
         GT_NG(); \
+        const int rp_base = bmap ? (int)(blockIdx.x % 8) * (T / 8) : 0, rp_gw = bmap ? (int)(blockIdx.x / 8) * 8 + (tid_ >> 6) : (gt >> 6), rp_ngw = bmap ? (int)gridDim.x : (ng >> 6), rp_end = bmap ? ((int)(blockIdx.x % 8) + 1) * (T / 8) : T, rp_flip = bmap ? (2 * (int)(blockIdx.x % 8) + 1) * (T / 8) - 1 : -1;     \
         static_assert(DEPTH == 2, "the residual stream is carried from layer 0 to layer 1 as xb * rinv"); \
-        if (l == 0) row_pass<1>(nullptr, (const bf16_t*)(p.ws + WS_XB), (const bf16_t*)(p.ws + WS_Y), p.post_norm, nullptr, (bf16_t*)(p.ws + WS_XB), (float*)(p.ws + WS_RINV), gt >> 6, ng >> 6, lane); \
-        else row_pass<2>(nullptr, (const bf16_t*)(p.ws + WS_XB), (const bf16_t*)(p.ws + WS_Y), p.post_norm + l * DM, p.out, nullptr, (float*)(p.ws + WS_RINV), gt >> 6, ng >> 6, lane); \
+        if (l == 0) row_pass_pf<1>((const bf16_t*)(p.ws + WS_XB), (const bf16_t*)(p.ws + WS_Y), p.post_norm, nullptr, (bf16_t*)(p.ws + WS_XB), (float*)(p.ws + WS_RINV), rp_base, rp_gw, rp_ngw, lane, rp_end, rp_flip); \
+        else row_pass_pf<2>((const bf16_t*)(p.ws + WS_XB), (const bf16_t*)(p.ws + WS_Y), p.post_norm + l * DM, p.out, nullptr, (float*)(p.ws + WS_RINV), rp_base, rp_gw, rp_ngw, lane, rp_end, rp_flip); \
     } while (0)
     MEGA_LAYER(0);
-    for (int rep = 0; rep < REP_SYNC; ++rep) GRID_SYNC();
+    for (int rep = 0; rep < REP_SYNC; ++rep) LOCAL_SYNC();
     MEGA_LAYER(1);
     static_assert(DEPTH == 2, "two layers, each its own copy of the layer body");
 #undef MEGA_LAYER
```

New measurement: 1.378 ms (median of 2 runs). 7.5% less time.
